# Kernel optimization log

Hardware: AMD Instinct MI355X
Metric: run time of the kernel (lower is better)

## Reference

```python
"""Hybrid decoder trunk: DEPTH pre-norm residual layers over x (BATCH, SEQ, D_MODEL) -> (BATCH, SEQ, D_MODEL).
Even layers: one combined input projection feeding two parallel head groups, (A) sliding-window GQA with
learned per-head attention sinks and (B) differential attention. Their head outputs are concatenated and
passed through one output projection. Odd layers: (C) stick-breaking attention over all heads.
Every layer is followed by a gated FFN with a causal depthwise conv (width 3). One T5 relative-position bias
table (32 buckets x softmax heads) is shared by all layers and added to every softmax logit (A and B);
stick-breaking uses no positional encoding. A final RMSNorm is applied at the end.
"""
import math
import jax, jax.numpy as jnp
from jax import lax

D_MODEL = 1024
BATCH = 16
SEQ = 4096
DEPTH = 4

HEAD_DIM = 64
BLOCK = 128
A_HEADS = D_MODEL // (2 * HEAD_DIM)
A_KV_HEADS = 2
A_GROUP = A_HEADS // A_KV_HEADS
WINDOW = 128
B_HEADS = D_MODEL // (4 * HEAD_DIM)
B_VDIM = 2 * HEAD_DIM
C_HEADS = D_MODEL // HEAD_DIM
N_BUCKETS = 32
MAX_EXACT = N_BUCKETS // 2
MAX_DISTANCE = 128
SOFT_HEADS = A_HEADS + B_HEADS
A_Q = A_HEADS * HEAD_DIM
A_KV = A_KV_HEADS * HEAD_DIM
B_QK = B_HEADS * 2 * HEAD_DIM
B_V = B_HEADS * B_VDIM
EVEN_IN = A_Q + 2 * A_KV + 2 * B_QK + B_V
EVEN_OUT = A_Q + B_V
EVEN_SPLITS = [A_Q, A_Q + A_KV, A_Q + 2 * A_KV, A_Q + 2 * A_KV + B_QK, A_Q + 2 * A_KV + 2 * B_QK]
C_WIDTH = C_HEADS * HEAD_DIM
ODD_IN = 3 * C_WIDTH
D_FF = 2816
CONV_W = 3
N_EVEN = (DEPTH + 1) // 2
N_ODD = DEPTH // 2
EPS = 1e-6
SCALE = HEAD_DIM ** -0.5


def rms_norm(x, g):
    x32 = x.astype(jnp.float32)
    y = x32 * lax.rsqrt(jnp.mean(x32 * x32, axis=-1, keepdims=True) + EPS)
    return (y * g.astype(jnp.float32)).astype(x.dtype)


def t5_bucket(dist):
    """Causal T5 bucket of distance t - s (int32 >= 0 where used)."""
    n = jnp.maximum(dist, 0)
    nf = jnp.maximum(n, 1).astype(jnp.float32)
    large = MAX_EXACT + (jnp.log(nf / MAX_EXACT) / math.log(MAX_DISTANCE / MAX_EXACT)
                         * (N_BUCKETS - MAX_EXACT)).astype(jnp.int32)
    large = jnp.minimum(large, N_BUCKETS - 1)
    return jnp.where(n < MAX_EXACT, n, large)


def sliding_window_sink_attention(q, k, v, sinks, bias_table):
    """q: (B,S,A_HEADS,d); k,v: (B,S,A_KV_HEADS,d); sinks: (A_HEADS,). Returns (B,S,A_Q)."""
    bsz, seq = q.shape[:2]
    nb = seq // BLOCK
    qb = q.reshape(bsz, nb, BLOCK, A_KV_HEADS, A_GROUP, HEAD_DIM)

    def band(t):
        tb = t.reshape(bsz, nb, BLOCK, A_KV_HEADS, HEAD_DIM)
        prev = jnp.concatenate([jnp.zeros_like(tb[:, :1]), tb[:, :-1]], axis=1)
        return jnp.concatenate([prev, tb], axis=2)

    kb, vb = band(k), band(v)
    qi = jnp.arange(BLOCK)[:, None]
    kj = jnp.arange(2 * BLOCK)[None, :]
    dist = qi + BLOCK - kj
    in_window = (dist >= 0) & (dist < WINDOW)
    blk = jnp.arange(nb)[:, None, None]
    valid = in_window[None] & (blk * BLOCK - BLOCK + kj[None] >= 0)
    bias = bias_table[t5_bucket(dist)]
    bias = bias.reshape(BLOCK, 2 * BLOCK, A_KV_HEADS, A_GROUP).transpose(2, 3, 0, 1)
    s = jnp.einsum('bnqhgd,bnkhd->bnhgqk', qb, kb).astype(jnp.float32) * SCALE + bias
    s = jnp.where(valid[None, :, None, None], s, -jnp.inf)
    sink = sinks.astype(jnp.float32).reshape(A_KV_HEADS, A_GROUP)[None, None, :, :, None, None]
    m = jnp.maximum(jnp.max(s, axis=-1, keepdims=True), sink)
    p = jnp.exp(s - m)
    w = p / (jnp.sum(p, axis=-1, keepdims=True) + jnp.exp(sink - m))
    o = jnp.einsum('bnhgqk,bnkhd->bnqhgd', w.astype(v.dtype), vb)
    return o.reshape(bsz, seq, A_Q)


def differential_attention(q1, q2, k1, k2, v, lam, lambda_init, bias_table, gain):
    """q*,k*: (B,S,B_HEADS,d); v: (B,S,B_HEADS,2d). Causal; swept in query blocks. Returns (B,S,B_V)."""
    bsz, seq = q1.shape[:2]
    nb = seq // BLOCK
    kpos = jnp.arange(seq)

    def block(i):
        start = i * BLOCK
        qpos = start + jnp.arange(BLOCK)
        dist = qpos[:, None] - kpos[None, :]
        causal = dist >= 0
        bias = bias_table[t5_bucket(dist)].transpose(2, 0, 1)

        def probs(q, k):
            qb = lax.dynamic_slice_in_dim(q, start, BLOCK, axis=1)
            s = jnp.einsum('bqhd,bkhd->bhqk', qb, k).astype(jnp.float32) * SCALE + bias
            return jax.nn.softmax(jnp.where(causal, s, -jnp.inf), axis=-1)

        w = probs(q1, k1) - lam * probs(q2, k2)
        return jnp.einsum('bhqk,bkhe->bqhe', w.astype(v.dtype), v)

    o = lax.map(block, jnp.arange(nb))
    o = o.transpose(1, 0, 2, 3, 4).reshape(bsz, seq, B_HEADS, B_VDIM)
    o = rms_norm(o, gain) * (1.0 - lambda_init)
    return o.reshape(bsz, seq, B_V)


def stick_breaking_attention(q, k, v):
    """q,k,v: (B,S,C_HEADS,d). A[t,s] = beta_ts * prod_{s<j<t}(1-beta_tj), s < t. Returns (B,S,C_WIDTH)."""
    bsz, seq = q.shape[:2]
    nb = seq // BLOCK
    kpos = jnp.arange(seq)

    def block(i):
        start = i * BLOCK
        qb = lax.dynamic_slice_in_dim(q, start, BLOCK, axis=1)
        qpos = start + jnp.arange(BLOCK)
        strict = (qpos[:, None] - kpos[None, :]) > 0
        z = jnp.einsum('bqhd,bkhd->bhqk', qb, k).astype(jnp.float32) * SCALE
        log_beta = jax.nn.log_sigmoid(z)
        log_1m_beta = jnp.where(strict, log_beta - z, 0.0)
        later = lax.cumsum(log_1m_beta, axis=3, reverse=True) - log_1m_beta
        a = jnp.where(strict, jnp.exp(log_beta + later), 0.0)
        return jnp.einsum('bhqk,bkhd->bqhd', a.astype(v.dtype), v)

    o = lax.map(block, jnp.arange(nb))
    return o.transpose(1, 0, 2, 3, 4).reshape(bsz, seq, C_WIDTH)


def conv_gated_ffn(h, w_up, w_conv, b_conv, w_down):
    """h: (B,S,D). Up-projection -> causal depthwise conv (width 3) -> SiLU gate -> down-projection."""
    seq = h.shape[1]
    u = h @ w_up
    up = jnp.pad(u, ((0, 0), (CONV_W - 1, 0), (0, 0)))
    u = sum(up[:, tap:tap + seq] * w_conv[tap] for tap in range(CONV_W)) + b_conv
    gate, val = jnp.split(u, 2, axis=-1)
    return (jax.nn.silu(gate) * val) @ w_down


def setup_inputs(seed: int = 0) -> dict:
    key = jax.random.key(seed)
    ks = jax.random.split(key, 22)

    def nrm(k, shape, scale):
        return jax.random.normal(k, shape, jnp.float32) * scale

    return {
        "x": nrm(ks[0], (BATCH, SEQ, D_MODEL), 1.0),
        "rel_bias": nrm(ks[1], (N_BUCKETS, SOFT_HEADS), 0.5),
        "norm_mix": 1.0 + nrm(ks[2], (DEPTH, D_MODEL), 0.02),
        "norm_ffn": 1.0 + nrm(ks[3], (DEPTH, D_MODEL), 0.02),
        "norm_final": 1.0 + nrm(ks[4], (D_MODEL,), 0.02),
        "w_in_even": nrm(ks[5], (N_EVEN, D_MODEL, EVEN_IN), D_MODEL ** -0.5),
        "w_out_even": nrm(ks[6], (N_EVEN, EVEN_OUT, D_MODEL), EVEN_OUT ** -0.5),
        "sinks": nrm(ks[7], (N_EVEN, A_HEADS), 0.5),
        "lam_q1": nrm(ks[8], (N_EVEN, HEAD_DIM), 0.1),
        "lam_k1": nrm(ks[9], (N_EVEN, HEAD_DIM), 0.1),
        "lam_q2": nrm(ks[10], (N_EVEN, HEAD_DIM), 0.1),
        "lam_k2": nrm(ks[11], (N_EVEN, HEAD_DIM), 0.1),
        "diff_norm": 1.0 + nrm(ks[12], (N_EVEN, B_VDIM), 0.02),
        "w_in_odd": nrm(ks[13], (N_ODD, D_MODEL, ODD_IN), D_MODEL ** -0.5),
        "w_out_odd": nrm(ks[14], (N_ODD, C_WIDTH, D_MODEL), C_WIDTH ** -0.5),
        "ffn_up": nrm(ks[15], (DEPTH, D_MODEL, 2 * D_FF), D_MODEL ** -0.5),
        "ffn_conv": nrm(ks[16], (DEPTH, CONV_W, 2 * D_FF), CONV_W ** -0.5),
        "ffn_conv_b": nrm(ks[17], (DEPTH, 2 * D_FF), 0.02),
        "ffn_down": nrm(ks[18], (DEPTH, D_FF, D_MODEL), D_FF ** -0.5),
    }


def reference(x, rel_bias, norm_mix, norm_ffn, norm_final, w_in_even, w_out_even, sinks,
              lam_q1, lam_k1, lam_q2, lam_k2, diff_norm, w_in_odd, w_out_odd,
              ffn_up, ffn_conv, ffn_conv_b, ffn_down):
    bsz, seq = x.shape[:2]
    for layer in range(DEPTH):
        h = rms_norm(x, norm_mix[layer])
        if layer % 2 == 0:
            e = layer // 2
            proj = h @ w_in_even[e]
            aq, ak, av, bq, bk, bv = jnp.split(proj, EVEN_SPLITS, axis=-1)
            aq = aq.reshape(bsz, seq, A_HEADS, HEAD_DIM)
            ak = ak.reshape(bsz, seq, A_KV_HEADS, HEAD_DIM)
            av = av.reshape(bsz, seq, A_KV_HEADS, HEAD_DIM)
            oa = sliding_window_sink_attention(aq, ak, av, sinks[e], rel_bias[:, :A_HEADS])
            bq = bq.reshape(bsz, seq, B_HEADS, 2, HEAD_DIM)
            bk = bk.reshape(bsz, seq, B_HEADS, 2, HEAD_DIM)
            bv = bv.reshape(bsz, seq, B_HEADS, B_VDIM)
            lambda_init = 0.8 - 0.6 * math.exp(-0.3 * layer)
            lam = (jnp.exp(jnp.sum(lam_q1[e].astype(jnp.float32) * lam_k1[e].astype(jnp.float32)))
                   - jnp.exp(jnp.sum(lam_q2[e].astype(jnp.float32) * lam_k2[e].astype(jnp.float32)))
                   + lambda_init)
            ob = differential_attention(bq[..., 0, :], bq[..., 1, :], bk[..., 0, :], bk[..., 1, :], bv,
                                        lam, lambda_init, rel_bias[:, A_HEADS:], diff_norm[e])
            x = x + jnp.concatenate([oa, ob], axis=-1) @ w_out_even[e]
        else:
            o = layer // 2
            cq, ck, cv = jnp.split(h @ w_in_odd[o], 3, axis=-1)
            shp = (bsz, seq, C_HEADS, HEAD_DIM)
            oc = stick_breaking_attention(cq.reshape(shp), ck.reshape(shp), cv.reshape(shp))
            x = x + oc @ w_out_odd[o]
        h = rms_norm(x, norm_ffn[layer])
        x = x + conv_gated_ffn(h, ffn_up[layer], ffn_conv[layer], ffn_conv_b[layer], ffn_down[layer])
    return rms_norm(x, norm_final)
```

## Files before the change

### kernel.hip

```cpp
#include <hip/hip_runtime.h>
#include <hip/hip_cooperative_groups.h>
#include <cstdio>
#include <cstdint>
namespace cg = cooperative_groups;
namespace pg8 {
#define PG8_LAS __attribute__((address_space(3)))
typedef unsigned short bf16_t;
typedef short bf16x8 __attribute__((ext_vector_type(8)));
typedef float f32x4 __attribute__((ext_vector_type(4)));
typedef unsigned u32x4 __attribute__((ext_vector_type(4)));
constexpr int BM = 256, BK = 64, HALF = 128, HTB = HALF * BK * 2  , STAGE_BYTES = 8 * HTB, NXCD = 8, WGM = 8;

__host__ __device__ __forceinline__ int lds_byte(int r, int c) { const int st = (r >> 4) * 2 + (c >> 5), rr = r & 15, cc = c & 31, ob = rr * 64 + cc * 2; return st * 1024 + (ob ^ (((ob >> 9) & 1) << 5)); }
__host__ __device__ __forceinline__ void stage_rc(int b, int& R, int& C) { const int st = b / 1024, sb = b % 1024, swz = sb ^ (((sb >> 9) & 1) << 5); R = (st >> 1) * 16 + swz / 64; C = (st & 1) * 32 + (swz % 64) / 2; }
__host__ __device__ __forceinline__ int perm32(int rho) { const int n = rho >> 4, i = rho & 15; return 8 * (i >> 2) + 4 * n + (i & 3); }

struct Unit { int pm, pn; };
struct Gemm { const bf16_t* A; const bf16_t* Bt; int M, N, K; };

struct StaticOrder {
    int nM, nN, nwg, G, c;
    __host__ __device__ void init(int M, int N, int G_, int c_) { nM = M / BM; nN = N / BM; nwg = nM * nN; G = G_; c = c_; }
    __host__ __device__ bool next(int i, Unit& u) const {
        const long L = (long)i * G + c; if (L >= nwg) return false;
        int wgid = (int)L; { const int q = nwg / NXCD, r = nwg % NXCD, xcd = wgid % NXCD, off = wgid / NXCD; wgid = (xcd < r ? xcd * (q + 1) : r * (q + 1) + (xcd - r) * q) + off; }
        const int nig = WGM * nN, gid = wgid / nig, fm = gid * WGM, gsz = (nM - fm) < WGM ? (nM - fm) : WGM;
        u.pm = fm + ((wgid % nig) % gsz); u.pn = (wgid % nig) / gsz; return true;
    }
    __device__ __forceinline__ void a_ready(const Unit&) const {}
    __device__ __forceinline__ void done(const Unit&) const {}
};

__device__ __forceinline__ unsigned cvt_pk_bf16(float lo, float hi) { unsigned r; asm volatile("v_cvt_pk_bf16_f32 %0, %1, %2" : "=v"(r) : "v"(lo), "v"(hi)); return r; }
typedef float f32x2 __attribute__((ext_vector_type(2)));
typedef unsigned u32x2 __attribute__((ext_vector_type(2)));
constexpr float RMS_EPS = 1e-6f;
struct EpiScaleBf16 {
    static constexpr bool PERM = true, AFTER_DRAIN = false;
    bf16_t* O; int ldc; const float* ssq;
    __device__ __forceinline__ void operator()(const f32x4 (&acc)[2][2][4][2], const Unit& u, int wr, int wc, int fr, int fq) const {
        const int row0 = u.pm * BM + wr * 64 + fr, col0 = u.pn * BM + wc * 32 + 8 * fq;
        f32x4 part[2][4];
#pragma unroll
        for (int ai = 0; ai < 2; ++ai)
#pragma unroll
            for (int m = 0; m < 4; ++m) part[ai][m] = *(const f32x4*)(ssq + (size_t)(row0 + ai * HALF + m * 16) * 16 + fq * 4);
#pragma unroll
        for (int ai = 0; ai < 2; ++ai)
#pragma unroll
            for (int m = 0; m < 4; ++m) { const int row = row0 + ai * HALF + m * 16; bf16_t* rowp = O + (size_t)row * ldc + col0;
                float t = (part[ai][m][0] + part[ai][m][1]) + (part[ai][m][2] + part[ai][m][3]);
                t += __shfl_xor(t, 16); t += __shfl_xor(t, 32);
                const float rs = __builtin_amdgcn_rsqf(t * (1.0f / 1024.0f) + RMS_EPS);
#pragma unroll
                for (int bj = 0; bj < 2; ++bj) { const f32x4 v0 = acc[ai][bj][m][0] * rs, v1 = acc[ai][bj][m][1] * rs;
                    u32x4 w; w.x = cvt_pk_bf16(v0[0], v0[1]); w.y = cvt_pk_bf16(v0[2], v0[3]); w.z = cvt_pk_bf16(v1[0], v1[1]); w.w = cvt_pk_bf16(v1[2], v1[3]);
                    *(u32x4*)(rowp + bj * HALF) = w; } }
    }
};
struct EpiResid {
    static constexpr bool PERM = false, AFTER_DRAIN = false;
    const float* base; float* out; bf16_t* xb; float* ssq;
    __device__ __forceinline__ void operator()(const f32x4 (&acc)[2][2][4][2], const Unit& u, int wr, int wc, int fr, int fq) const {
        const int col0 = u.pn * BM + wc * 32 + 4 * fq;
        const size_t off0 = (size_t)(u.pm * BM + wr * 64 + fr) * 1024 + col0;
        f32x4 nx[2][2];
#pragma unroll
        for (int bj = 0; bj < 2; ++bj)
#pragma unroll
            for (int n = 0; n < 2; ++n) nx[bj][n] = *(const f32x4*)(base + off0 + bj * HALF + n * 16);
#pragma unroll
        for (int g = 0; g < 8; ++g) { const int ai = g >> 2, m = g & 3; const int row = u.pm * BM + ai * HALF + wr * 64 + m * 16 + fr; const size_t off = (size_t)row * 1024 + col0; float q = 0.f;
            f32x4 cu[2][2];
#pragma unroll
            for (int bj = 0; bj < 2; ++bj)
#pragma unroll
                for (int n = 0; n < 2; ++n) cu[bj][n] = nx[bj][n];
            if (g < 7) { const size_t offn = off0 + (size_t)(((g + 1) >> 2) * HALF + ((g + 1) & 3) * 16) * 1024;
#pragma unroll
                for (int bj = 0; bj < 2; ++bj)
#pragma unroll
                    for (int n = 0; n < 2; ++n) nx[bj][n] = *(const f32x4*)(base + offn + bj * HALF + n * 16); }
#pragma unroll
            for (int bj = 0; bj < 2; ++bj)
#pragma unroll
                for (int n = 0; n < 2; ++n) { const f32x4 o = cu[bj][n] + acc[ai][bj][m][n];
                    *(f32x4*)(out + off + bj * HALF + n * 16) = o; q += (o[0] * o[0] + o[1] * o[1]) + (o[2] * o[2] + o[3] * o[3]);
                    u32x2 w; w.x = cvt_pk_bf16(o[0], o[1]); w.y = cvt_pk_bf16(o[2], o[3]); *(u32x2*)(xb + off + bj * HALF + n * 16) = w; }
            q += __shfl_xor(q, 16); q += __shfl_xor(q, 32);
            if (fq == 0) ssq[(size_t)row * 16 + u.pn * 4 + wc] = q;
            asm volatile("" ::: "memory"); }
    }
};
template <class Epi, class Sched, bool ALIGN_EPI = false, bool SP2 = false>
__device__ __forceinline__ void gemm_phase(PG8_LAS unsigned char* lds, const Gemm g, const Sched& S, const Epi& E) {
    int tid_ = threadIdx.x; asm volatile("" : "+v"(tid_));
    const int tid = tid_, wid = __builtin_amdgcn_readfirstlane(tid >> 6), lane = tid & 63, wr = wid >> 2, wc = wid & 3, fr = lane & 15, fq = lane >> 4;
    const int K = g.K, nt = K / BK;
    unsigned voffA[2], voffB[2];
#pragma unroll
    for (int i = 0; i < 2; ++i) { int R, C; stage_rc(tid * 16 + i * 8192, R, C); const int Rb = Epi::PERM ? ((R & ~31) + perm32(R & 31)) : R;
        voffA[i] = (unsigned)(R * K + C) * 2u; voffB[i] = (unsigned)(Rb * K + C) * 2u; }
    const size_t kstep = (size_t)(BK * 2);
    const size_t hstep = (size_t)HALF * K * 2;
    const size_t tstep = 2 * hstep;
    const unsigned ldsw = (unsigned)wid * 1024u;
    const int aoff = lds_byte(wr * 64 + fr, fq * 8), boff = lds_byte(wc * 32 + fr, fq * 8);
#define PG8_SA(b, h) (((b) * 2 + (h)) * HTB)
#define PG8_SB(b, h) ((4 + (b) * 2 + (h)) * HTB)
#define PG8_STAGE(bufoff, gbase, voff) do { _Pragma("unroll") for (int _i = 0; _i < 2; ++_i) \
        __builtin_amdgcn_global_load_lds((const unsigned*)((const char*)(gbase) + (voff)[_i]), (PG8_LAS unsigned*)(lds + (bufoff) + ldsw + _i * 8192), 16, 0, 0); } while (0)
#define PG8_LDA(dst, b, h) do { _Pragma("unroll") for (int m = 0; m < 4; ++m) _Pragma("unroll") for (int k = 0; k < 2; ++k) dst[m][k] = *(const PG8_LAS bf16x8*)(lds + PG8_SA(b, h) + aoff + m * 2048 + k * 1024); } while (0)
#define PG8_LDB(dst, b, h) do { _Pragma("unroll") for (int n = 0; n < 2; ++n) _Pragma("unroll") for (int k = 0; k < 2; ++k) dst[n][k] = *(const PG8_LAS bf16x8*)(lds + PG8_SB(b, h) + boff + n * 2048 + k * 1024); } while (0)
#define PG8_MMA(ai, bj, At, Bt) do { __builtin_amdgcn_s_setprio(1); _Pragma("unroll") for (int m = 0; m < 4; ++m) _Pragma("unroll") for (int n = 0; n < 2; ++n) _Pragma("unroll") for (int k = 0; k < 2; ++k) \
        acc[ai][bj][m][n] = __builtin_amdgcn_mfma_f32_16x16x32_bf16(Bt[n][k], At[m][k], acc[ai][bj][m][n], 0, 0, 0); __builtin_amdgcn_s_setprio(0); } while (0)
#define PG8_WAIT_V(n) asm volatile("s_waitcnt vmcnt(" #n ")" ::: "memory")
#define PG8_WAIT_L(n) asm volatile("s_waitcnt lgkmcnt(" #n ")" ::: "memory")
#define PG8_BAR __builtin_amdgcn_s_barrier()
#define PG8_SCHED __builtin_amdgcn_sched_barrier(0)
    Unit cur, nxt; int ui = 0;
    if (!S.next(0, cur)) return;
    f32x4 acc[2][2][4][2];
#pragma unroll
    for (int a = 0; a < 2; ++a)
#pragma unroll
        for (int b = 0; b < 2; ++b)
#pragma unroll
            for (int m = 0; m < 4; ++m)
#pragma unroll
                for (int n = 0; n < 2; ++n) acc[a][b][m][n] = (f32x4){0.f, 0.f, 0.f, 0.f};
    bf16x8 At[4][2], B0[2][2], B1[2][2];
    const char* cA = (const char*)g.A + (size_t)cur.pm * tstep; const char* cB = (const char*)g.Bt + (size_t)cur.pn * tstep;
    S.a_ready(cur);
    if constexpr (SP2) {
        PG8_STAGE(PG8_SB(0, 0), cB, voffB); PG8_STAGE(PG8_SB(0, 1), cB + hstep, voffB); PG8_STAGE(PG8_SA(0, 0), cA, voffA); PG8_STAGE(PG8_SA(0, 1), cA + hstep, voffA);
        if (wr == 1) PG8_BAR;
        PG8_WAIT_V(2); PG8_BAR;
        PG8_STAGE(PG8_SB(1, 0), cB + kstep, voffB); PG8_STAGE(PG8_SA(1, 0), cA + kstep, voffA); PG8_STAGE(PG8_SB(1, 1), cB + hstep + kstep, voffB);
        PG8_WAIT_V(6); PG8_BAR;
    } else {
        PG8_STAGE(PG8_SB(0, 0), cB, voffB); PG8_STAGE(PG8_SA(0, 0), cA, voffA); PG8_STAGE(PG8_SB(0, 1), cB + hstep, voffB); PG8_STAGE(PG8_SA(0, 1), cA + hstep, voffA);
        if (wr == 1) PG8_BAR;
        PG8_WAIT_V(4); PG8_BAR;
        PG8_STAGE(PG8_SB(1, 0), cB + kstep, voffB); PG8_STAGE(PG8_SA(1, 0), cA + kstep, voffA); PG8_STAGE(PG8_SB(1, 1), cB + hstep + kstep, voffB);
        PG8_WAIT_V(6); PG8_BAR;
    }
    for (;;) {
        const bool has_next = S.next(ui + 1, nxt);
        const char* nA = has_next ? (const char*)g.A + (size_t)nxt.pm * tstep : cA; const char* nB = has_next ? (const char*)g.Bt + (size_t)nxt.pn * tstep : cB;
        for (int t = 0; t < nt; t += 2) {
            const bool last = (t == nt - 2);
            const char* a1 = cA + (size_t)(t + 1) * kstep;
            const char* a2 = last ? nA : cA + (size_t)(t + 2) * kstep; const char* b2 = last ? nB : cB + (size_t)(t + 2) * kstep;
            const char* a3 = a2 + kstep; const char* b3 = b2 + kstep;
            if (last && has_next) S.a_ready(nxt);
            if constexpr (SP2) {
            PG8_LDB(B0, 0, 0); PG8_LDB(B1, 0, 1); PG8_SCHED; PG8_LDA(At, 0, 0); PG8_STAGE(PG8_SA(1, 1), a1 + hstep, voffA);
            PG8_WAIT_V(8); PG8_WAIT_L(0); PG8_BAR; PG8_MMA(0, 0, At, B0); PG8_MMA(0, 1, At, B1); PG8_BAR; PG8_SCHED;
            PG8_LDA(At, 0, 1); PG8_STAGE(PG8_SB(0, 0), b2, voffB); PG8_STAGE(PG8_SB(0, 1), b2 + hstep, voffB); PG8_STAGE(PG8_SA(0, 0), a2, voffA);
            PG8_WAIT_V(8); PG8_WAIT_L(0); PG8_BAR; PG8_MMA(1, 0, At, B0); PG8_MMA(1, 1, At, B1); PG8_BAR; PG8_SCHED;
            PG8_LDB(B0, 1, 0); PG8_LDB(B1, 1, 1); PG8_SCHED; PG8_LDA(At, 1, 0); PG8_STAGE(PG8_SA(0, 1), a2 + hstep, voffA);
            PG8_WAIT_V(8); PG8_WAIT_L(0); PG8_BAR; PG8_MMA(0, 0, At, B0); PG8_MMA(0, 1, At, B1); PG8_BAR; PG8_SCHED;
            PG8_LDA(At, 1, 1); PG8_STAGE(PG8_SB(1, 0), b3, voffB); PG8_STAGE(PG8_SB(1, 1), b3 + hstep, voffB); PG8_STAGE(PG8_SA(1, 0), a3, voffA);
            PG8_WAIT_V(8); PG8_WAIT_L(0); PG8_BAR; PG8_MMA(1, 0, At, B0); PG8_MMA(1, 1, At, B1); PG8_BAR; PG8_SCHED;
            } else {
            PG8_LDB(B0, 0, 0); PG8_SCHED; PG8_LDA(At, 0, 0); PG8_STAGE(PG8_SA(1, 1), a1 + hstep, voffA);
            PG8_WAIT_L(8); PG8_BAR; PG8_WAIT_L(0); PG8_MMA(0, 0, At, B0); PG8_BAR; PG8_SCHED;
            PG8_LDB(B1, 0, 1); PG8_STAGE(PG8_SB(0, 0), b2, voffB);
            PG8_BAR; PG8_WAIT_L(0); PG8_MMA(0, 1, At, B1); PG8_BAR;
            PG8_LDA(At, 0, 1); PG8_STAGE(PG8_SA(0, 0), a2, voffA);
            PG8_BAR; PG8_WAIT_L(0); PG8_MMA(1, 0, At, B0); PG8_BAR; PG8_SCHED;
            PG8_STAGE(PG8_SB(0, 1), b2 + hstep, voffB);
            PG8_WAIT_V(6); PG8_BAR; PG8_MMA(1, 1, At, B1); PG8_BAR;
            PG8_LDB(B0, 1, 0); PG8_SCHED; PG8_LDA(At, 1, 0); PG8_STAGE(PG8_SA(0, 1), a2 + hstep, voffA);
            PG8_WAIT_L(8); PG8_BAR; PG8_WAIT_L(0); PG8_MMA(0, 0, At, B0); PG8_BAR; PG8_SCHED;
            PG8_LDB(B1, 1, 1); PG8_STAGE(PG8_SB(1, 0), b3, voffB);
            PG8_BAR; PG8_WAIT_L(0); PG8_MMA(0, 1, At, B1); PG8_BAR;
            PG8_LDA(At, 1, 1); PG8_STAGE(PG8_SA(1, 0), a3, voffA);
            PG8_BAR; PG8_WAIT_L(0); PG8_MMA(1, 0, At, B0); PG8_BAR; PG8_SCHED;
            PG8_STAGE(PG8_SB(1, 1), b3 + hstep, voffB);
            PG8_WAIT_V(6); PG8_BAR; PG8_MMA(1, 1, At, B1); PG8_BAR;
            }
        }
        if constexpr (ALIGN_EPI) { if (wr == 0) PG8_BAR; }
        if constexpr (!Epi::AFTER_DRAIN) { E(acc, cur, wr, wc, fr, fq); S.done(cur); }
        if (!has_next) break;
#pragma unroll
        for (int a = 0; a < 2; ++a)
#pragma unroll
            for (int b = 0; b < 2; ++b)
#pragma unroll
                for (int m = 0; m < 4; ++m)
#pragma unroll
                    for (int n = 0; n < 2; ++n) acc[a][b][m][n] = (f32x4){0.f, 0.f, 0.f, 0.f};
        cur = nxt; cA = nA; cB = nB; ++ui;
        if constexpr (ALIGN_EPI) { if (wr == 1) PG8_BAR; }
    }
    PG8_WAIT_V(0);
    if constexpr (!ALIGN_EPI) { if (wr == 0) PG8_BAR; }
    PG8_BAR;
    if constexpr (Epi::AFTER_DRAIN) { E.fused(acc, cur, wr, wc, fr, fq, lds, wid, lane); S.done(cur); }
#undef PG8_SA
#undef PG8_SB
#undef PG8_STAGE
#undef PG8_LDA
#undef PG8_LDB
#undef PG8_MMA
#undef PG8_WAIT_V
#undef PG8_WAIT_L
#undef PG8_BAR
#undef PG8_SCHED
}
}
namespace att {
#define ALAS __attribute__((address_space(3)))
typedef unsigned short bf16_t;
typedef short bf16x8 __attribute__((ext_vector_type(8)));
typedef float f32x16 __attribute__((ext_vector_type(16)));
typedef float f32x4 __attribute__((ext_vector_type(4)));
typedef unsigned u32x4 __attribute__((ext_vector_type(4)));
typedef unsigned u32x2 __attribute__((ext_vector_type(2)));
constexpr int KROW = 144;
constexpr int KBUF = 64 * KROW;
constexpr int VBUF = 128 * KROW;
constexpr int L_K = 0, L_V = 2 * KBUF, L_BT = L_V + 2 * VBUF, L_END = L_BT + 512;
constexpr float LOG2E = 1.4426950408889634f;
constexpr float QSCALE = 0.125f * 1.4426950408889634f;
#define CR(r) (((r) & 3) + 8 * ((r) >> 2))
__device__ __forceinline__ unsigned cvtpk(float lo, float hi) { unsigned r; asm volatile("v_cvt_pk_bf16_f32 %0, %1, %2" : "=v"(r) : "v"(lo), "v"(hi)); return r; }
__device__ __forceinline__ float ex2(float x) { return __builtin_amdgcn_exp2f(x); }
__device__ __forceinline__ float rcpf_(float x) { return __builtin_amdgcn_rcpf(x); }

template <int DV> struct Pref { u32x4 k; u32x4 v[DV / 64]; };

template <int DV> __device__ __forceinline__ void tile_load(Pref<DV>& pf, const bf16_t* Kp, const bf16_t* Vp, int pitch, int kt, int tid) {
    const int krow = tid >> 3, kc = (tid & 7) * 8;
    pf.k = *(const u32x4*)(Kp + (size_t)(kt * 64 + krow) * pitch + kc);
#pragma unroll
    for (int i = 0; i < DV / 64; ++i) { const int vrow = tid & 63, vc = ((tid >> 6) + 8 * i) * 8;
        pf.v[i] = *(const u32x4*)(Vp + (size_t)(kt * 64 + vrow) * pitch + vc); }
}
template <int DV> __device__ __forceinline__ void tile_store(const Pref<DV>& pf, ALAS unsigned char* kbuf, ALAS unsigned char* vbuf, int tid) {
    const int krow = tid >> 3, kc = (tid & 7) * 8;
    *(ALAS u32x4*)(kbuf + krow * KROW + kc * 2) = pf.k;
#pragma unroll
    for (int i = 0; i < DV / 64; ++i) { const int vrow = tid & 63, vc = ((tid >> 6) + 8 * i) * 8;
        const int kk = vrow & 15, pos = (vrow & ~15) + 8 * ((kk >> 2) & 1) + (kk & 3) + 4 * (kk >> 3);
        ALAS unsigned char* d = vbuf + vc * KROW + pos * 2;
#pragma unroll
        for (int j = 0; j < 8; ++j) { const unsigned w = pf.v[i][j >> 1]; *(ALAS unsigned short*)(d + j * KROW) = (unsigned short)((j & 1) ? (w >> 16) : (w & 0xffffu)); } }
}

template <int DV> __device__ __forceinline__ void pv_slab(const ALAS unsigned char* vbuf, int s, u32x4 w, f32x16 (&o)[DV / 32], int l32, int hi) {
    const bf16x8 pfr = __builtin_bit_cast(bf16x8, w);
#pragma unroll
    for (int db = 0; db < DV / 32; ++db) {
        const bf16x8 vf = *(const ALAS bf16x8*)(vbuf + (db * 32 + l32) * KROW + s * 32 + hi * 16);
        o[db] = __builtin_amdgcn_mfma_f32_32x32x16_bf16(vf, pfr, o[db], 0, 0, 0); }
    if (DV > 64) __builtin_amdgcn_sched_barrier(0);
}

template <int MODE, int DV, bool MASKED>
__device__ __forceinline__ void tile_compute(const ALAS unsigned char* kbuf, const ALAS unsigned char* vbuf, const bf16x8 (&qf)[4], f32x16 (&o)[DV / 32],
                                             float& st_m, float& st_l, int lim, const ALAS float* btab, float cbias, int lane) {
    const int l32 = lane & 31, hi = lane >> 5;
    if constexpr (MODE == 0) {
        f32x16 p0, p1;
#pragma unroll
        for (int r = 0; r < 16; ++r) { p0[r] = 0.f; p1[r] = 0.f; }
        { const ALAS unsigned char* kb = kbuf + l32 * KROW + hi * 16;
#pragma unroll
          for (int d0 = 0; d0 < 4; ++d0) {
              const bf16x8 k0 = *(const ALAS bf16x8*)(kb + d0 * 32);
              const bf16x8 k1 = *(const ALAS bf16x8*)(kb + 32 * KROW + d0 * 32);
              p0 = __builtin_amdgcn_mfma_f32_32x32x16_bf16(k0, qf[d0], p0, 0, 0, 0);
              p1 = __builtin_amdgcn_mfma_f32_32x32x16_bf16(k1, qf[d0], p1, 0, 0, 0); } }
        __builtin_amdgcn_sched_barrier(0);
#pragma unroll
        for (int r = 0; r < 16; ++r) {
            float a = rcpf_(1.0f + ex2(p0[r])), b = rcpf_(1.0f + ex2(p1[r]));
            if (MASKED) { a = (CR(r) < lim) ? a : 1.0f; b = (CR(r) + 32 < lim) ? b : 1.0f; }
            p0[r] = a; p1[r] = b; }
        float g[8], hs[8], pr[8];
#pragma unroll
        for (int i = 0; i < 4; ++i) { g[i] = (p0[4 * i] * p0[4 * i + 1]) * (p0[4 * i + 2] * p0[4 * i + 3]); g[4 + i] = (p1[4 * i] * p1[4 * i + 1]) * (p1[4 * i + 2] * p1[4 * i + 3]); }
#pragma unroll
        for (int i = 0; i < 8; ++i) { const float h = __shfl_xor(g[i], 32); pr[i] = g[i] * h; hs[i] = hi ? 1.0f : h; }
        float T = st_m;
#pragma unroll
        for (int i = 7; i >= 0; --i) {
            float R = hs[i] * T; T = T * pr[i];
            if (i >= 4) { const int b = 4 * (i - 4);
                float R2 = R * p1[b + 3]; p1[b + 3] = R - R2; float R1 = R2 * p1[b + 2]; p1[b + 2] = R2 - R1; float R0 = R1 * p1[b + 1]; p1[b + 1] = R1 - R0; p1[b] = R0 - R0 * p1[b]; }
            else { const int b = 4 * i;
                float R2 = R * p0[b + 3]; p0[b + 3] = R - R2; float R1 = R2 * p0[b + 2]; p0[b + 2] = R2 - R1; float R0 = R1 * p0[b + 1]; p0[b + 1] = R1 - R0; p0[b] = R0 - R0 * p0[b]; }
        }
        st_m = T;
        __builtin_amdgcn_sched_barrier(0);
#pragma unroll
        for (int s = 0; s < 4; ++s) {
            u32x4 w;
            if (s == 0) { w.x = cvtpk(p0[0], p0[1]); w.y = cvtpk(p0[2], p0[3]); w.z = cvtpk(p0[4], p0[5]); w.w = cvtpk(p0[6], p0[7]); }
            else if (s == 1) { w.x = cvtpk(p0[8], p0[9]); w.y = cvtpk(p0[10], p0[11]); w.z = cvtpk(p0[12], p0[13]); w.w = cvtpk(p0[14], p0[15]); }
            else if (s == 2) { w.x = cvtpk(p1[0], p1[1]); w.y = cvtpk(p1[2], p1[3]); w.z = cvtpk(p1[4], p1[5]); w.w = cvtpk(p1[6], p1[7]); }
            else { w.x = cvtpk(p1[8], p1[9]); w.y = cvtpk(p1[10], p1[11]); w.z = cvtpk(p1[12], p1[13]); w.w = cvtpk(p1[14], p1[15]); }
            pv_slab<DV>(vbuf, s, w, o, l32, hi);
        }
    } else {
        const float NEG = -__builtin_inff();
#pragma unroll
        for (int hk = 0; hk < 2; ++hk) {
            f32x16 p;
#pragma unroll
            for (int r = 0; r < 16; ++r) p[r] = 0.f;
            { const ALAS unsigned char* kb = kbuf + (32 * hk + l32) * KROW + hi * 16;
#pragma unroll
              for (int d0 = 0; d0 < 4; ++d0) { const bf16x8 k0 = *(const ALAS bf16x8*)(kb + d0 * 32); p = __builtin_amdgcn_mfma_f32_32x32x16_bf16(k0, qf[d0], p, 0, 0, 0); } }
            __builtin_amdgcn_sched_barrier(0);
            if (MASKED) {
#pragma unroll
                for (int r = 0; r < 16; ++r) {
                    const int d0 = lim - 32 * hk - CR(r);
                    const float b0 = btab[min(max(d0, 0), 127)];
                    const bool v0 = (MODE == 2) ? ((unsigned)d0 < 128u) : (d0 >= 0);
                    p[r] = v0 ? p[r] + b0 : NEG; }
            } else {
#pragma unroll
                for (int r = 0; r < 16; ++r) p[r] += cbias;
            }
            float mt = fmaxf(p[0], p[1]);
#pragma unroll
            for (int r = 2; r < 16; ++r) mt = fmaxf(mt, p[r]);
            mt = fmaxf(mt, __shfl_xor(mt, 32));
            if (__any(mt > st_m)) {
                const float mn = fmaxf(st_m, mt), f = ex2(st_m - mn);
                st_l *= f; st_m = mn;
#pragma unroll
                for (int db = 0; db < DV / 32; ++db)
#pragma unroll
                    for (int r = 0; r < 16; ++r) o[db][r] *= f;
            }
            float s = 0.f;
#pragma unroll
            for (int r = 0; r < 16; ++r) { p[r] = ex2(p[r] - st_m); s += p[r]; }
            st_l += s;
            __builtin_amdgcn_sched_barrier(0);
#pragma unroll
            for (int s2 = 0; s2 < 2; ++s2) {
                u32x4 w; w.x = cvtpk(p[8 * s2], p[8 * s2 + 1]); w.y = cvtpk(p[8 * s2 + 2], p[8 * s2 + 3]); w.z = cvtpk(p[8 * s2 + 4], p[8 * s2 + 5]); w.w = cvtpk(p[8 * s2 + 6], p[8 * s2 + 7]);
                pv_slab<DV>(vbuf, 2 * hk + s2, w, o, l32, hi);
            }
        }
    }
}

template <int MODE, int DV>
__device__ __forceinline__ void attn_core(const bf16_t* Qp, const bf16_t* Kp, const bf16_t* Vp, int pitch, int q0, int kt0, int nt, int dir,
                                          ALAS unsigned char* lds, f32x16 (&o)[DV / 32], float& st_m, float& st_l) {
    int tid_ = threadIdx.x; asm volatile("" : "+v"(tid_));
    const int tid = tid_, lane = tid & 63, l32 = lane & 31, hi = lane >> 5, wid = __builtin_amdgcn_readfirstlane(tid >> 6);
    const int qw = q0 + 32 * wid, t = qw + l32;
    const ALAS float* btab = (const ALAS float*)(lds + L_BT);
    bf16x8 qf[4];
#pragma unroll
    for (int d0 = 0; d0 < 4; ++d0) qf[d0] = *(const bf16x8*)(Qp + (size_t)t * pitch + d0 * 16 + hi * 8);
#pragma unroll
    for (int db = 0; db < DV / 32; ++db)
#pragma unroll
        for (int r = 0; r < 16; ++r) o[db][r] = 0.f;
    st_m = (MODE == 0) ? 1.0f : -1e30f; st_l = 0.f;
    Pref<DV> pf;
    tile_load<DV>(pf, Kp, Vp, pitch, kt0, tid);
    tile_store<DV>(pf, lds + L_K, lds + L_V, tid);
    __syncthreads();
    const float cbias = (MODE == 1) ? btab[127] : 0.f;
    for (int it = 0; it < nt; ++it) {
        const int kt = kt0 + dir * it, cur = it & 1, kbase = kt * 64;
        if (it + 1 < nt) tile_load<DV>(pf, Kp, Vp, pitch, kt + dir, tid);
        const ALAS unsigned char* kb = lds + L_K + cur * KBUF; const ALAS unsigned char* vb = lds + L_V + cur * VBUF;
        const int lim = t - kbase - 4 * hi;
        if (MODE == 0) {
            if (kbase <= qw + 31) { if (kbase + 63 >= qw) tile_compute<0, DV, true>(kb, vb, qf, o, st_m, st_l, lim, btab, cbias, lane); else tile_compute<0, DV, false>(kb, vb, qf, o, st_m, st_l, lim, btab, cbias, lane); }
        } else if (MODE == 1) {
            if (kbase <= qw + 31) { if (qw - (kbase + 63) < 113) tile_compute<1, DV, true>(kb, vb, qf, o, st_m, st_l, lim, btab, cbias, lane); else tile_compute<1, DV, false>(kb, vb, qf, o, st_m, st_l, lim, btab, cbias, lane); }
        } else {
            if (kbase <= qw + 31 && kbase + 63 >= qw - 127) tile_compute<2, DV, true>(kb, vb, qf, o, st_m, st_l, lim, btab, cbias, lane);
        }
        if (it + 1 < nt) tile_store<DV>(pf, lds + L_K + (cur ^ 1) * KBUF, lds + L_V + (cur ^ 1) * VBUF, tid);
        if (MODE == 0) {
            if (!__syncthreads_or(st_m != 0.0f)) break;
        } else __syncthreads();
    }
}
template <int DV> __device__ __forceinline__ void store_ot(const f32x16 (&o)[DV / 32], bf16_t* orow, int hi) {
#pragma unroll
    for (int db = 0; db < DV / 32; ++db)
#pragma unroll
        for (int rg = 0; rg < 4; ++rg) { u32x2 w; w.x = cvtpk(o[db][4 * rg], o[db][4 * rg + 1]); w.y = cvtpk(o[db][4 * rg + 2], o[db][4 * rg + 3]);
            *(u32x2*)(orow + 32 * db + 8 * rg + 4 * hi) = w; }
}
}
#ifndef REP_INPROJ
#define REP_INPROJ 1
#endif
#ifndef REP_DIFF
#define REP_DIFF 1
#endif
#ifndef REP_SWA
#define REP_SWA 1
#endif
#ifndef REP_SB
#define REP_SB 1
#endif
#ifndef REP_UP
#define REP_UP 1
#endif
#ifndef REP_CONV
#define REP_CONV 1
#endif
#ifndef PH_DIFF
#define PH_DIFF 1
#endif
#ifndef PH_SWA
#define PH_SWA 1
#endif
#ifndef PH_SB
#define PH_SB 1
#endif
#ifndef PH_CONV
#define PH_CONV 1
#endif
#define LAS __attribute__((address_space(3)))
typedef unsigned short bf16;
typedef float f32x4 __attribute__((ext_vector_type(4)));
typedef unsigned v4u __attribute__((ext_vector_type(4)));
typedef unsigned v2u __attribute__((ext_vector_type(2)));
constexpr int NWAVES = 8;
constexpr int SEQ = 4096, NB = 16, MTOK = NB * SEQ, DM = 1024, DFF = 2816, DUP = 2 * DFF;
constexpr int EVEN_IN = 2304, ODD_IN = 3072;
constexpr size_t MiB = 1u << 20;
constexpr size_t WS_SSQ = 1 * MiB;
constexpr size_t WS_WINE = 8 * MiB, WS_WOUTE = 17 * MiB, WS_WINO = 21 * MiB, WS_WOUTO = 33 * MiB, WS_WUP = 37 * MiB, WS_WDN = 81 * MiB;
constexpr size_t WS_XB = 104 * MiB, WS_R = 232 * MiB;
constexpr size_t WS_PROJ = WS_R, WS_AO = WS_R + 384 * MiB, WS_U = WS_R, WS_G = WS_R + 352 * MiB;
constexpr int LDS_BYTES = 147456, LDS_MISC = 139264;
constexpr int HALF_ROWS = MTOK / 2;

struct Args {
    const float* x; const float* rel_bias; const float* norm_mix; const float* norm_ffn; const float* norm_final;
    const float* w_in_even; const float* w_out_even; const float* sinks; const float* lam_q1; const float* lam_k1; const float* lam_q2; const float* lam_k2;
    const float* diff_norm; const float* w_in_odd; const float* w_out_odd; const float* ffn_up; const float* ffn_conv; const float* ffn_conv_b; const float* ffn_down;
    float* out; unsigned char* ws;
};

__device__ const unsigned char T5B[128] = {0, 1, 2, 3, 4, 5, 6, 7, 8, 9, 10, 11, 12, 13, 14, 15, 16, 16, 16, 17, 17, 18, 18, 18, 19, 19, 19, 20, 20, 20, 20, 21, 21, 21, 21, 22, 22, 22, 22, 22, 23, 23, 23, 23, 23, 23, 24, 24, 24, 24, 24, 24, 25, 25, 25, 25, 25, 25, 25, 26, 26, 26, 26, 26, 26, 26, 26, 27, 27, 27, 27, 27, 27, 27, 27, 27, 27, 28, 28, 28, 28, 28, 28, 28, 28, 28, 28, 29, 29, 29, 29, 29, 29, 29, 29, 29, 29, 29, 29, 30, 30, 30, 30, 30, 30, 30, 30, 30, 30, 30, 30, 30, 30, 31, 31, 31, 31, 31, 31, 31, 31, 31, 31, 31, 31, 31, 31, 31};

__device__ __forceinline__ float wave_sum(float v) {
#pragma unroll
    for (int o = 1; o < 64; o <<= 1) v += __shfl_xor(v, o);
    return v;
}
__device__ __forceinline__ unsigned f2bf(float f) { unsigned u = __builtin_bit_cast(unsigned, f); return (u + 0x7fffu + ((u >> 16) & 1u)) >> 16; }
__device__ __forceinline__ unsigned pk2(float lo, float hi) { return f2bf(lo) | (f2bf(hi) << 16); }

__device__ __forceinline__ void transpose_item(const float* W, int K, int N, bf16* WT, const float* gk, int a0, int a1, int b0, int b1, float cs, LAS float* scr, int item, int lane) {
    const int nblk = N / 32, kb = item / nblk, nb = item % nblk, k0 = 64 * kb, n0 = 32 * nb;
    const int nn = n0 + (lane & 31);
    const float csc = ((nn >= a0 && nn < a1) || (nn >= b0 && nn < b1)) ? cs : 1.0f;
#pragma unroll 8
    for (int i = 0; i < 32; ++i) { const int kk = 2 * i + (lane >> 5); const float gv = gk ? gk[k0 + kk] : 1.0f; scr[kk * 33 + (lane & 31)] = W[(size_t)(k0 + kk) * N + nn] * (gv * csc); }
    asm volatile("s_waitcnt lgkmcnt(0)" ::: "memory");
    const int c = lane & 7;
#pragma unroll
    for (int j = 0; j < 4; ++j) { const int n = (lane >> 3) + 8 * j; const LAS float* s = scr + (8 * c) * 33 + n;
        v4u o; o.x = pk2(s[0 * 33], s[1 * 33]); o.y = pk2(s[2 * 33], s[3 * 33]); o.z = pk2(s[4 * 33], s[5 * 33]); o.w = pk2(s[6 * 33], s[7 * 33]);
        *(v4u*)(WT + (size_t)(n0 + n) * K + k0 + 8 * c) = o; }
    asm volatile("s_waitcnt lgkmcnt(0)" ::: "memory");
}

#define XB_TMO      128
#define XB_XCNT(j)  (256  + 64 * (j))
#define XB_XSUB(j)  (1280 + 64 * (j))
#define XB_XGEN(j)  (2304 + 64 * (j))
#define XB_TOP      3328
#define XB_TOPGEN   3392
#define XCD_BAR_WORDS 3456
#define XB_SPIN_CAP (1u << 18)

__device__ __forceinline__ unsigned xb_ld(unsigned* p)              { return __hip_atomic_load(p, __ATOMIC_RELAXED, __HIP_MEMORY_SCOPE_AGENT); }
__device__ __forceinline__ unsigned xb_add(unsigned* p, unsigned v) { return __hip_atomic_fetch_add(p, v, __ATOMIC_RELAXED, __HIP_MEMORY_SCOPE_AGENT); }
__device__ __forceinline__ unsigned xb_xcc_id() { return (unsigned)__builtin_amdgcn_s_getreg((3 << 11) | 20) & 0xFu; }
#define XB_SPIN(cond, bar) do { unsigned _sp = 0; while (cond) { __builtin_amdgcn_s_sleep(1); \
    if ((++_sp & 255u) == 0u) { if (xb_ld(&(bar)[XB_TMO])) break; if (_sp > XB_SPIN_CAP) { atomicAdd(&(bar)[XB_TMO], 1u); break; } } } } while (0)

struct XcdBarrier {
    unsigned* bar; unsigned x;
    volatile LAS unsigned* st;
};

__device__ __forceinline__ XcdBarrier xcd_barrier_post(unsigned* bar, volatile LAS unsigned* st) {
    XcdBarrier b; b.bar = bar; b.x = xb_xcc_id(); b.st = st;
    if (threadIdx.x == 0) (void)xb_add(&bar[XB_XCNT(b.x)], 1u);
    return b;
}
__device__ __forceinline__ void xcd_barrier_complete(unsigned* bar, unsigned x, unsigned& nloc, unsigned& nx) {
    const unsigned G = gridDim.x * gridDim.y * gridDim.z;
    unsigned sum, cnt, mine, sp = 0u;
    for (;;) {
        sum = 0u; cnt = 0u; mine = 0u;
#pragma unroll
        for (unsigned j = 0; j < 16; ++j) { const unsigned c = xb_ld(&bar[XB_XCNT(j)]); sum += c; cnt += (c > 0u) ? 1u : 0u; mine = (j == x) ? c : mine; }
        if (sum == G) break;
        __builtin_amdgcn_s_sleep(1);
        if ((++sp & 255u) == 0u) { if (xb_ld(&bar[XB_TMO])) break; if (sp > XB_SPIN_CAP) { atomicAdd(&bar[XB_TMO], 1u); break; } }
    }
    nloc = mine > 0u ? mine : 1u; nx = cnt > 0u ? cnt : 1u;
}

__device__ __forceinline__ void xcd_barrier(const XcdBarrier& b) {
    asm volatile("s_waitcnt vmcnt(0)" ::: "memory");
    __syncthreads();
    if (threadIdx.x == 0) {
        unsigned* bar = b.bar;
        __builtin_amdgcn_s_waitcnt(0);
        unsigned nloc = b.st[0], nx = b.st[1];
        if (nloc == 0u) { xcd_barrier_complete(bar, b.x, nloc, nx); b.st[0] = nloc; b.st[1] = nx; }
        const unsigned old = xb_add(&bar[XB_XSUB(b.x)], 1u);
        const unsigned gen = old / nloc;
        if (old + 1u == (gen + 1u) * nloc) {
            __builtin_amdgcn_fence(__ATOMIC_RELEASE, "agent");
            asm volatile("s_waitcnt vmcnt(0)" ::: "memory");
            const unsigned og = xb_add(&bar[XB_TOP], 1u);
            const unsigned tg = og / nx;
            if (og + 1u == (tg + 1u) * nx) xb_add(&bar[XB_TOPGEN], 1u);
            else XB_SPIN(xb_ld(&bar[XB_TOPGEN]) == tg, bar);
            __builtin_amdgcn_fence(__ATOMIC_ACQUIRE, "agent");
            xb_add(&bar[XB_XGEN(b.x)], 1u);
            asm volatile("s_waitcnt vmcnt(0)" ::: "memory");
        } else {
            XB_SPIN(xb_ld(&bar[XB_XGEN(b.x)]) == gen, bar);
            __builtin_amdgcn_fence(__ATOMIC_ACQUIRE, "agent");
            asm volatile("s_waitcnt vmcnt(0)" ::: "memory");
        }
    }
    __syncthreads();
}

__global__ void __launch_bounds__(NWAVES * 64, 2) mega_fwd(Args a) {
    extern __shared__ __attribute__((aligned(16))) unsigned char lds_raw[];
    cg::grid_group grid = cg::this_grid();
    LAS unsigned char* lds = (LAS unsigned char*)lds_raw;
    const int tid = threadIdx.x, lane = tid & 63, wave = __builtin_amdgcn_readfirstlane(tid >> 6);
    const int G = gridDim.x, bx = blockIdx.x;
    const int gw = bx * NWAVES + wave, NGW = G * NWAVES;
    unsigned char* ws = a.ws;
    float* ssq = (float*)(ws + WS_SSQ);
    bf16* xb = (bf16*)(ws + WS_XB);
    bf16* proj = (bf16*)(ws + WS_PROJ);
    bf16* ao = (bf16*)(ws + WS_AO);
    bf16* ubuf = (bf16*)(ws + WS_U);
    bf16* gbuf = (bf16*)(ws + WS_G);

    if (bx == 0) for (int i = tid; i < XCD_BAR_WORDS; i += NWAVES * 64) ((unsigned*)ws)[i] = 0u;
    if (tid < 2) ((LAS unsigned*)(lds + LDS_MISC))[tid] = 0u;
    {
        LAS float* scr = (LAS float*)(lds + wave * 16384);
        constexpr int I_INE = 16 * (EVEN_IN / 32), I_OUT = 16 * 32, I_INO = 16 * (ODD_IN / 32), I_UP = 16 * (DUP / 32), I_DN = (DFF / 64) * 32;
        constexpr int NITEMS = 2 * I_INE + 2 * I_OUT + 2 * I_INO + 2 * I_OUT + 4 * I_UP + 4 * I_DN;
        for (int it = gw; it < NITEMS; it += NGW) {
            int r = it;
            if (r < 2 * I_INE) { const int e = r / I_INE; r -= e * I_INE;
                transpose_item(a.w_in_even + (size_t)e * DM * EVEN_IN, DM, EVEN_IN, (bf16*)(ws + WS_WINE) + (size_t)e * EVEN_IN * DM, a.norm_mix + (2 * e) * DM, 0, 512, 768, 1280, att::QSCALE, scr, r, lane); continue; }
            r -= 2 * I_INE;
            if (r < 2 * I_OUT) { const int e = r / I_OUT; r -= e * I_OUT;
                transpose_item(a.w_out_even + (size_t)e * DM * DM, DM, DM, (bf16*)(ws + WS_WOUTE) + (size_t)e * DM * DM, nullptr, 0, 0, 0, 0, 1.f, scr, r, lane); continue; }
            r -= 2 * I_OUT;
            if (r < 2 * I_INO) { const int e = r / I_INO; r -= e * I_INO;
                transpose_item(a.w_in_odd + (size_t)e * DM * ODD_IN, DM, ODD_IN, (bf16*)(ws + WS_WINO) + (size_t)e * ODD_IN * DM, a.norm_mix + (2 * e + 1) * DM, 0, 1024, 0, 0, att::QSCALE, scr, r, lane); continue; }
            r -= 2 * I_INO;
            if (r < 2 * I_OUT) { const int e = r / I_OUT; r -= e * I_OUT;
                transpose_item(a.w_out_odd + (size_t)e * DM * DM, DM, DM, (bf16*)(ws + WS_WOUTO) + (size_t)e * DM * DM, nullptr, 0, 0, 0, 0, 1.f, scr, r, lane); continue; }
            r -= 2 * I_OUT;
            if (r < 4 * I_UP) { const int e = r / I_UP; r -= e * I_UP;
                transpose_item(a.ffn_up + (size_t)e * DM * DUP, DM, DUP, (bf16*)(ws + WS_WUP) + (size_t)e * DUP * DM, a.norm_ffn + e * DM, 0, 0, 0, 0, 1.f, scr, r, lane); continue; }
            r -= 4 * I_UP;
            { const int e = r / I_DN; r -= e * I_DN;
                transpose_item(a.ffn_down + (size_t)e * DFF * DM, DFF, DM, (bf16*)(ws + WS_WDN) + (size_t)e * DM * DFF, nullptr, 0, 0, 0, 0, 1.f, scr, r, lane); }
        }
        for (int m = gw; m < MTOK; m += NGW) {
            const f32x4* xr = (const f32x4*)(a.x + (size_t)m * DM) + lane; f32x4 v[4]; float s = 0.f;
#pragma unroll
            for (int j = 0; j < 4; ++j) { v[j] = xr[64 * j]; s += (v[j][0] * v[j][0] + v[j][1] * v[j][1]) + (v[j][2] * v[j][2] + v[j][3] * v[j][3]); }
            s = wave_sum(s);
            v2u* o8 = (v2u*)(xb + (size_t)m * DM) + lane;
#pragma unroll
            for (int j = 0; j < 4; ++j) { v2u w; w.x = pk2(v[j][0], v[j][1]); w.y = pk2(v[j][2], v[j][3]); o8[64 * j] = w; }
            if (lane < 16) ssq[(size_t)m * 16 + lane] = (lane == 0) ? s : 0.f;
        }
    }
    grid.sync();
    const XcdBarrier xbar = xcd_barrier_post((unsigned*)ws, (volatile LAS unsigned*)(lds + LDS_MISC));

    for (int layer = 0; layer < 4; ++layer) {
        const int e = layer >> 1; const bool even = (layer & 1) == 0;
        const float* xold = (layer == 0) ? a.x : a.out;
        {
            const int N = even ? EVEN_IN : ODD_IN;
            const bf16* wt = even ? (const bf16*)(ws + WS_WINE) + (size_t)e * EVEN_IN * DM : (const bf16*)(ws + WS_WINO) + (size_t)e * ODD_IN * DM;
            pg8::Gemm g{xb, wt, MTOK, N, DM}; pg8::StaticOrder S; S.init(MTOK, N, G, bx);
            pg8::EpiScaleBf16 E{proj, N, ssq};
            for (int rep_ = 0; rep_ < REP_INPROJ; ++rep_)
            pg8::gemm_phase<pg8::EpiScaleBf16, pg8::StaticOrder, true, true>(lds, g, S, E);
        }
        xcd_barrier(xbar);
        if (even) {
            int tq = threadIdx.x; asm volatile("" : "+v"(tq)); const int tid = tq, lane = tq & 63, l32 = lane & 31, hi = lane >> 5;
            float lam, one_m_li;
            { const float li = (layer == 0) ? 0.2f : 0.47071301839f;
              const float s1 = wave_sum(a.lam_q1[e * 64 + lane] * a.lam_k1[e * 64 + lane]), s2 = wave_sum(a.lam_q2[e * 64 + lane] * a.lam_k2[e * 64 + lane]);
              lam = __expf(s1) - __expf(s2) + li; lam = __builtin_bit_cast(float, __builtin_amdgcn_readfirstlane(__builtin_bit_cast(int, lam))); one_m_li = 1.0f - li; }
            LAS float* btab = (LAS float*)(lds + att::L_BT);

#if PH_DIFF
            for (int rep_ = 0; rep_ < REP_DIFF; ++rep_)
            for (int uidx = bx; uidx < 1024; uidx += G) {
                const int j = uidx >> 8, c = uidx & 255, bh = c >> 2, s = c & 3, b = bh >> 2, h = bh & 3;
                const int qb = (j == 0) ? s : (j == 1) ? 7 - s : (j == 2) ? 8 + s : 15 - s;
                if (tid < 128) btab[tid] = a.rel_bias[T5B[tid] * 12 + 8 + h] * att::LOG2E;
                const bf16* base = proj + (size_t)b * SEQ * EVEN_IN;
                const int q0 = qb * 256, nt = 4 * qb + 4, t = q0 + 32 * wave + l32;
                att::f32x16 o2[4]; float m2, l2; LAS unsigned* o1s = (LAS unsigned*)(lds + 57344 + wave * 8192) + lane;
                { float m1, l1;
                  att::attn_core<1, 128>(base + 768 + h * 128, base + 1280 + h * 128, base + 1792 + h * 128, EVEN_IN, q0, 0, nt, 1, lds, o2, m1, l1);
                  const float inv = __builtin_amdgcn_rcpf(l1 + __shfl_xor(l1, 32));
#pragma unroll
                  for (int db = 0; db < 4; ++db)
#pragma unroll
                      for (int k = 0; k < 8; ++k) o1s[(db * 8 + k) * 64] = att::cvtpk(o2[db][2 * k] * inv, o2[db][2 * k + 1] * inv); }
                att::attn_core<1, 128>(base + 768 + h * 128 + 64, base + 1280 + h * 128 + 64, base + 1792 + h * 128, EVEN_IN, q0, 0, nt, 1, lds, o2, m2, l2);
                { const float inv = lam * __builtin_amdgcn_rcpf(l2 + __shfl_xor(l2, 32)); float ss = 0.f;
#pragma unroll
                  for (int db = 0; db < 4; ++db)
#pragma unroll
                      for (int r = 0; r < 16; ++r) { const unsigned w = o1s[(db * 8 + (r >> 1)) * 64]; const float a1 = __uint_as_float((r & 1) ? (w & 0xffff0000u) : (w << 16));
                          const float v = a1 - inv * o2[db][r]; o2[db][r] = v; ss += v * v; }
                  ss += __shfl_xor(ss, 32);
                  const float rs = __builtin_amdgcn_rsqf(ss * (1.0f / 128.0f) + 1e-6f) * one_m_li;
                  const float* gn = a.diff_norm + e * 128;
#pragma unroll
                  for (int db = 0; db < 4; ++db)
#pragma unroll
                      for (int rg = 0; rg < 4; ++rg) { const f32x4 gv = *(const f32x4*)(gn + 32 * db + 8 * rg + 4 * hi);
#pragma unroll
                          for (int k = 0; k < 4; ++k) o2[db][4 * rg + k] *= rs * gv[k]; } }
                att::store_ot<128>(o2, ao + ((size_t)b * SEQ + t) * DM + 512 + h * 128, hi);
            }
#endif
#if PH_SWA
            for (int rep_ = 0; rep_ < REP_SWA; ++rep_)
            for (int uidx = bx; uidx < 2048; uidx += G) {
                const int qb = uidx & 15, qh = (uidx >> 4) & 7, b = uidx >> 7, kvh = qh >> 2;
                if (tid < 128) btab[tid] = a.rel_bias[T5B[tid] * 12 + qh] * att::LOG2E;
                const bf16* base = proj + (size_t)b * SEQ * EVEN_IN;
                const int q0 = qb * 256, t = q0 + 32 * wave + l32;
                const int kt0 = (qb * 4 - 2 > 0) ? qb * 4 - 2 : 0, nt = qb * 4 + 4 - kt0;
                att::f32x16 o[2]; float m, l;
                att::attn_core<2, 64>(base + qh * 64, base + 512 + kvh * 64, base + 640 + kvh * 64, EVEN_IN, q0, kt0, nt, 1, lds, o, m, l);
                const float sk = a.sinks[e * 8 + qh] * att::LOG2E;
                const float inv = __builtin_amdgcn_rcpf(l + __shfl_xor(l, 32) + __builtin_amdgcn_exp2f(sk - m));
#pragma unroll
                for (int db = 0; db < 2; ++db)
#pragma unroll
                    for (int r = 0; r < 16; ++r) o[db][r] *= inv;
                att::store_ot<64>(o, ao + ((size_t)b * SEQ + t) * DM + qh * 64, hi);
            }
#endif
        } else {
#if PH_SB
            int tq = threadIdx.x; asm volatile("" : "+v"(tq)); const int lane = tq & 63, l32 = lane & 31, hi = lane >> 5;
            for (int rep_ = 0; rep_ < REP_SB; ++rep_)
            for (int uidx = bx; uidx < 4096; uidx += G) {
                const int bh = uidx & 255, qb = 15 - (uidx >> 8), b = bh >> 4, h = bh & 15;
                const bf16* base = proj + (size_t)b * SEQ * ODD_IN;
                const int q0 = qb * 256, nt = 4 * qb + 4, t = q0 + 32 * wave + l32;
                att::f32x16 o[2]; float P, dummy;
                att::attn_core<0, 64>(base + h * 64, base + 1024 + h * 64, base + 2048 + h * 64, ODD_IN, q0, nt - 1, nt, -1, lds, o, P, dummy);
                att::store_ot<64>(o, ao + ((size_t)b * SEQ + t) * DM + h * 64, hi);
            }
#endif
        }
        xcd_barrier(xbar);
        {
            const bf16* wt = even ? (const bf16*)(ws + WS_WOUTE) + (size_t)e * DM * DM : (const bf16*)(ws + WS_WOUTO) + (size_t)e * DM * DM;
            pg8::Gemm g{ao, wt, MTOK, DM, DM}; pg8::StaticOrder S; S.init(MTOK, DM, G, bx);
            pg8::EpiResid E{xold, a.out, xb, ssq};
            pg8::gemm_phase<pg8::EpiResid, pg8::StaticOrder, true, true>(lds, g, S, E);
        }
        xcd_barrier(xbar);
        const bf16* wup = (const bf16*)(ws + WS_WUP) + (size_t)layer * DUP * DM;
        const bf16* wdn = (const bf16*)(ws + WS_WDN) + (size_t)layer * DM * DFF;
        for (int half = 0; half < 2; ++half) {
            const size_t r0 = (size_t)half * HALF_ROWS;
            {
                pg8::Gemm g{xb + r0 * DM, wup, HALF_ROWS, DUP, DM}; pg8::StaticOrder S; S.init(HALF_ROWS, DUP, G, bx);
                pg8::EpiScaleBf16 E{ubuf, DUP, ssq + r0 * 16};
                for (int rep_ = 0; rep_ < REP_UP; ++rep_)
                pg8::gemm_phase<pg8::EpiScaleBf16, pg8::StaticOrder, true, true>(lds, g, S, E);
            }
            xcd_barrier(xbar);
#if PH_CONV
            {
                const float* cw = a.ffn_conv + (size_t)layer * 3 * DUP; const float* cb = a.ffn_conv_b + (size_t)layer * DUP;
                constexpr int NCC = 6, NRC = HALF_ROWS / 32;
                int tq = threadIdx.x; asm volatile("" : "+v"(tq)); const int lane = tq & 63;
                for (int rep_ = 0; rep_ < REP_CONV; ++rep_)
                for (int it = gw; it < NCC * NRC; it += NGW) {
                    const int cc = it % NCC, rc = it / NCC, cgp = cc * 64 + lane;
                    if (cgp < DFF / 8) {
                        const int col = cgp * 8, row0 = rc * 32;
                        float wg[3][8], wv[3][8], bg[8], bv[8];
#pragma unroll
                        for (int tp = 0; tp < 3; ++tp)
#pragma unroll
                            for (int k = 0; k < 8; k += 4) { const f32x4 t1 = *(const f32x4*)(cw + tp * DUP + col + k), t2 = *(const f32x4*)(cw + tp * DUP + DFF + col + k);
#pragma unroll
                                for (int q = 0; q < 4; ++q) { wg[tp][k + q] = t1[q]; wv[tp][k + q] = t2[q]; } }
#pragma unroll
                        for (int k = 0; k < 8; k += 4) { const f32x4 t1 = *(const f32x4*)(cb + col + k), t2 = *(const f32x4*)(cb + DFF + col + k);
#pragma unroll
                            for (int q = 0; q < 4; ++q) { bg[k + q] = t1[q]; bv[k + q] = t2[q]; } }
                        float g2[8], g1[8], v2[8], v1[8];
                        const bool head = (row0 % SEQ) == 0;
                        {
                            v4u a2 = {0, 0, 0, 0}, a1 = {0, 0, 0, 0}, c2 = {0, 0, 0, 0}, c1 = {0, 0, 0, 0};
                            if (!head) { const bf16* up = ubuf + (size_t)(row0 - 2) * DUP + col; a2 = *(const v4u*)up; c2 = *(const v4u*)(up + DFF); a1 = *(const v4u*)(up + DUP); c1 = *(const v4u*)(up + DUP + DFF); }
#pragma unroll
                            for (int k = 0; k < 8; ++k) { const int sh = (k & 1) * 16;
                                g2[k] = __uint_as_float(((a2[k >> 1] >> sh) & 0xffffu) << 16); g1[k] = __uint_as_float(((a1[k >> 1] >> sh) & 0xffffu) << 16);
                                v2[k] = __uint_as_float(((c2[k >> 1] >> sh) & 0xffffu) << 16); v1[k] = __uint_as_float(((c1[k >> 1] >> sh) & 0xffffu) << 16); }
                        }
                        for (int r = 0; r < 32; ++r) {
                            const bf16* up = ubuf + (size_t)(row0 + r) * DUP + col;
                            const v4u a0 = *(const v4u*)up, c0 = *(const v4u*)(up + DFF);
                            float res[8];
#pragma unroll
                            for (int k = 0; k < 8; ++k) { const int sh = (k & 1) * 16;
                                const float g0 = __uint_as_float(((a0[k >> 1] >> sh) & 0xffffu) << 16), v0 = __uint_as_float(((c0[k >> 1] >> sh) & 0xffffu) << 16);
                                const float gg = bg[k] + wg[0][k] * g2[k] + wg[1][k] * g1[k] + wg[2][k] * g0;
                                const float vv = bv[k] + wv[0][k] * v2[k] + wv[1][k] * v1[k] + wv[2][k] * v0;
                                const float sg = gg * __builtin_amdgcn_rcpf(1.0f + __builtin_amdgcn_exp2f(-gg * att::LOG2E));
                                res[k] = sg * vv; g2[k] = g1[k]; g1[k] = g0; v2[k] = v1[k]; v1[k] = v0; }
                            v4u w; w.x = pk2(res[0], res[1]); w.y = pk2(res[2], res[3]); w.z = pk2(res[4], res[5]); w.w = pk2(res[6], res[7]);
                            *(v4u*)(gbuf + (size_t)(row0 + r) * DFF + col) = w;
                        }
                    }
                }
            }
#endif
            xcd_barrier(xbar);
            {
                pg8::Gemm g{gbuf, wdn, HALF_ROWS, DM, DFF}; pg8::StaticOrder S; S.init(HALF_ROWS, DM, G, bx);
                pg8::EpiResid E{a.out + r0 * DM, a.out + r0 * DM, xb + r0 * DM, ssq + r0 * 16};
                pg8::gemm_phase<pg8::EpiResid, pg8::StaticOrder, true, true>(lds, g, S, E);
            }
            if (half == 1) xcd_barrier(xbar);
        }
    }
    { int tq = threadIdx.x; asm volatile("" : "+v"(tq)); const int lane = tq & 63;
    for (int m = gw; m < MTOK; m += NGW) {
        f32x4* xr = (f32x4*)(a.out + (size_t)m * DM) + lane; f32x4 v[4]; float s = 0.f;
#pragma unroll
        for (int j = 0; j < 4; ++j) { v[j] = xr[64 * j]; s += (v[j][0] * v[j][0] + v[j][1] * v[j][1]) + (v[j][2] * v[j][2] + v[j][3] * v[j][3]); }
        s = wave_sum(s);
        const float rs = __builtin_amdgcn_rsqf(s * (1.0f / DM) + 1e-6f);
#pragma unroll
        for (int j = 0; j < 4; ++j) { const f32x4 gv = *((const f32x4*)a.norm_final + lane + 64 * j); xr[64 * j] = v[j] * rs * gv; }
    } }
}

extern "C" void kernel_launch(void* const* d_in, const int* in_sizes, int n_in, void* d_out, int out_size, void* d_ws, size_t ws_size, hipStream_t stream) {
    static int grid = 0;
    if (grid == 0) {
        int dev = 0, cus = 0, per_cu = 0;
        (void)hipGetDevice(&dev);
        (void)hipDeviceGetAttribute(&cus, hipDeviceAttributeMultiprocessorCount, dev);
        (void)hipFuncSetAttribute((const void*)mega_fwd, hipFuncAttributeMaxDynamicSharedMemorySize, LDS_BYTES);
        (void)hipOccupancyMaxActiveBlocksPerMultiprocessor(&per_cu, (const void*)mega_fwd, NWAVES * 64, LDS_BYTES);
        if (per_cu < 1) per_cu = 1;
        grid = cus * per_cu;
        if (n_in != 19 || ws_size < 1024 * MiB) fprintf(stderr, "kernel_launch: unexpected n_in %d / ws %zu\n", n_in, ws_size);
    }
    Args a{};
    a.x = (const float*)d_in[0]; a.rel_bias = (const float*)d_in[1]; a.norm_mix = (const float*)d_in[2]; a.norm_ffn = (const float*)d_in[3]; a.norm_final = (const float*)d_in[4];
    a.w_in_even = (const float*)d_in[5]; a.w_out_even = (const float*)d_in[6]; a.sinks = (const float*)d_in[7]; a.lam_q1 = (const float*)d_in[8]; a.lam_k1 = (const float*)d_in[9];
    a.lam_q2 = (const float*)d_in[10]; a.lam_k2 = (const float*)d_in[11]; a.diff_norm = (const float*)d_in[12]; a.w_in_odd = (const float*)d_in[13]; a.w_out_odd = (const float*)d_in[14];
    a.ffn_up = (const float*)d_in[15]; a.ffn_conv = (const float*)d_in[16]; a.ffn_conv_b = (const float*)d_in[17]; a.ffn_down = (const float*)d_in[18];
    a.out = (float*)d_out; a.ws = (unsigned char*)d_ws;
    void* args[] = {&a};
    hipError_t err = hipLaunchCooperativeKernel((const void*)mega_fwd, dim3(grid), dim3(NWAVES * 64), args, LDS_BYTES, stream);
    if (err != hipSuccess) fprintf(stderr, "kernel_launch: cooperative launch failed: %s (grid %d)\n", hipGetErrorString(err), grid);
}
```

Measured before the change: 11.54 ms.

## Ping-pong softmax/MFMA schedule for SWA and diff attention with transposed V reads

Adds a new attention core in which two wave groups run QK, softmax and PV phases offset from each other under explicit barriers. This lets MFMA work from one group overlap softmax work in the other, and the next K/V tile is prefetched two steps ahead. V is now stored row-major in LDS and read with ds_read_tr16 transposed loads instead of scalar transposed stores. The running max is folded into the MFMA accumulator initialisation, and permlane32_swap replaces some shuffles. The residual GEMM epilogue switches to permuted columns with wider 128-bit stores. LDS use grows, which adds barrier overhead and may reduce occupancy.

```diff
diff --git a/kernel.hip b/kernel.hip
--- a/kernel.hip
+++ b/kernel.hip
@@ -59,34 +59,37 @@
     }
 };
 struct EpiResid {
-    static constexpr bool PERM = false, AFTER_DRAIN = false;
+    static constexpr bool PERM = true, AFTER_DRAIN = false;
     const float* base; float* out; bf16_t* xb; float* ssq;
     __device__ __forceinline__ void operator()(const f32x4 (&acc)[2][2][4][2], const Unit& u, int wr, int wc, int fr, int fq) const {
-        const int col0 = u.pn * BM + wc * 32 + 4 * fq;
+        const int col0 = u.pn * BM + wc * 32 + 8 * fq;
         const size_t off0 = (size_t)(u.pm * BM + wr * 64 + fr) * 1024 + col0;
-        f32x4 nx[2][2];
-#pragma unroll
-        for (int bj = 0; bj < 2; ++bj)
-#pragma unroll
-            for (int n = 0; n < 2; ++n) nx[bj][n] = *(const f32x4*)(base + off0 + bj * HALF + n * 16);
+        f32x4 nx[2][2][2];
+#pragma unroll
+        for (int g = 0; g < 2; ++g) { const size_t offn = off0 + (size_t)(g * 16) * 1024;
+#pragma unroll
+            for (int bj = 0; bj < 2; ++bj)
+#pragma unroll
+                for (int n = 0; n < 2; ++n) nx[g][bj][n] = *(const f32x4*)(base + offn + bj * HALF + n * 4); }
+        asm volatile("" ::: "memory");
 #pragma unroll
         for (int g = 0; g < 8; ++g) { const int ai = g >> 2, m = g & 3; const int row = u.pm * BM + ai * HALF + wr * 64 + m * 16 + fr; const size_t off = (size_t)row * 1024 + col0; float q = 0.f;
             f32x4 cu[2][2];
 #pragma unroll
             for (int bj = 0; bj < 2; ++bj)
 #pragma unroll
-                for (int n = 0; n < 2; ++n) cu[bj][n] = nx[bj][n];
-            if (g < 7) { const size_t offn = off0 + (size_t)(((g + 1) >> 2) * HALF + ((g + 1) & 3) * 16) * 1024;
+                for (int n = 0; n < 2; ++n) cu[bj][n] = nx[g & 1][bj][n];
+            if (g < 6) { const size_t offn = off0 + (size_t)(((g + 2) >> 2) * HALF + ((g + 2) & 3) * 16) * 1024;
 #pragma unroll
                 for (int bj = 0; bj < 2; ++bj)
 #pragma unroll
-                    for (int n = 0; n < 2; ++n) nx[bj][n] = *(const f32x4*)(base + offn + bj * HALF + n * 16); }
-#pragma unroll
-            for (int bj = 0; bj < 2; ++bj)
-#pragma unroll
-                for (int n = 0; n < 2; ++n) { const f32x4 o = cu[bj][n] + acc[ai][bj][m][n];
-                    *(f32x4*)(out + off + bj * HALF + n * 16) = o; q += (o[0] * o[0] + o[1] * o[1]) + (o[2] * o[2] + o[3] * o[3]);
-                    u32x2 w; w.x = cvt_pk_bf16(o[0], o[1]); w.y = cvt_pk_bf16(o[2], o[3]); *(u32x2*)(xb + off + bj * HALF + n * 16) = w; }
+                    for (int n = 0; n < 2; ++n) nx[g & 1][bj][n] = *(const f32x4*)(base + offn + bj * HALF + n * 4); }
+#pragma unroll
+            for (int bj = 0; bj < 2; ++bj) { const f32x4 o0 = cu[bj][0] + acc[ai][bj][m][0], o1 = cu[bj][1] + acc[ai][bj][m][1];
+                *(f32x4*)(out + off + bj * HALF) = o0; *(f32x4*)(out + off + bj * HALF + 4) = o1;
+                q += ((o0[0] * o0[0] + o0[1] * o0[1]) + (o0[2] * o0[2] + o0[3] * o0[3])) + ((o1[0] * o1[0] + o1[1] * o1[1]) + (o1[2] * o1[2] + o1[3] * o1[3]));
+                u32x4 w; w.x = cvt_pk_bf16(o0[0], o0[1]); w.y = cvt_pk_bf16(o0[2], o0[3]); w.z = cvt_pk_bf16(o1[0], o1[1]); w.w = cvt_pk_bf16(o1[2], o1[3]);
+                *(u32x4*)(xb + off + bj * HALF) = w; }
             q += __shfl_xor(q, 16); q += __shfl_xor(q, 32);
             if (fq == 0) ssq[(size_t)row * 16 + u.pn * 4 + wc] = q;
             asm volatile("" ::: "memory"); }
@@ -222,8 +225,11 @@
 typedef unsigned u32x2 __attribute__((ext_vector_type(2)));
 constexpr int KROW = 144;
 constexpr int KBUF = 64 * KROW;
-constexpr int VBUF = 128 * KROW;
+constexpr int VBUF = 64 * 320;
+template <int DV> struct VRow { static constexpr int B = (DV == 128) ? 320 : 192; };
 constexpr int L_K = 0, L_V = 2 * KBUF, L_BT = L_V + 2 * VBUF, L_END = L_BT + 512;
+constexpr int L_O1 = L_END;
+constexpr int L_QS = L_O1 + 65536;
 constexpr float LOG2E = 1.4426950408889634f;
 constexpr float QSCALE = 0.125f * 1.4426950408889634f;
 #define CR(r) (((r) & 3) + 8 * ((r) >> 2))
@@ -231,31 +237,36 @@
 __device__ __forceinline__ float ex2(float x) { return __builtin_amdgcn_exp2f(x); }
 __device__ __forceinline__ float rcpf_(float x) { return __builtin_amdgcn_rcpf(x); }
 
+typedef short v4i16_t __attribute__((ext_vector_type(4)));
+__device__ __forceinline__ v4i16_t vtr(const ALAS unsigned char* p) { return __builtin_amdgcn_ds_read_tr16_b64_v4i16((ALAS v4i16_t*)p); }
+template <int DV> __device__ __forceinline__ bf16x8 vfrag(const ALAS unsigned char* vb, int s, int db) {
+    const v4i16_t lo = vtr(vb + (16 * s) * VRow<DV>::B + 64 * db), hi4 = vtr(vb + (16 * s + 8) * VRow<DV>::B + 64 * db);
+    return __builtin_shufflevector(lo, hi4, 0, 1, 2, 3, 4, 5, 6, 7);
+}
+template <int DV> __device__ __forceinline__ int vtr_lane_off(int lane) { return (4 * (lane >> 5) + ((lane & 15) >> 2)) * VRow<DV>::B + (16 * ((lane >> 4) & 1) + 4 * (lane & 3)) * 2; }
+__device__ __forceinline__ float pair_max(float x) { auto rr = __builtin_amdgcn_permlane32_swap(__float_as_uint(x), __float_as_uint(x), false, false); return fmaxf(__uint_as_float(rr[0]), __uint_as_float(rr[1])); }
 template <int DV> struct Pref { u32x4 k; u32x4 v[DV / 64]; };
 
 template <int DV> __device__ __forceinline__ void tile_load(Pref<DV>& pf, const bf16_t* Kp, const bf16_t* Vp, int pitch, int kt, int tid) {
     const int krow = tid >> 3, kc = (tid & 7) * 8;
     pf.k = *(const u32x4*)(Kp + (size_t)(kt * 64 + krow) * pitch + kc);
 #pragma unroll
-    for (int i = 0; i < DV / 64; ++i) { const int vrow = tid & 63, vc = ((tid >> 6) + 8 * i) * 8;
+    for (int i = 0; i < DV / 64; ++i) { const int c = tid + i * 512, vrow = c / (DV / 8), vc = (c % (DV / 8)) * 8;
         pf.v[i] = *(const u32x4*)(Vp + (size_t)(kt * 64 + vrow) * pitch + vc); }
 }
 template <int DV> __device__ __forceinline__ void tile_store(const Pref<DV>& pf, ALAS unsigned char* kbuf, ALAS unsigned char* vbuf, int tid) {
     const int krow = tid >> 3, kc = (tid & 7) * 8;
     *(ALAS u32x4*)(kbuf + krow * KROW + kc * 2) = pf.k;
 #pragma unroll
-    for (int i = 0; i < DV / 64; ++i) { const int vrow = tid & 63, vc = ((tid >> 6) + 8 * i) * 8;
-        const int kk = vrow & 15, pos = (vrow & ~15) + 8 * ((kk >> 2) & 1) + (kk & 3) + 4 * (kk >> 3);
-        ALAS unsigned char* d = vbuf + vc * KROW + pos * 2;
-#pragma unroll
-        for (int j = 0; j < 8; ++j) { const unsigned w = pf.v[i][j >> 1]; *(ALAS unsigned short*)(d + j * KROW) = (unsigned short)((j & 1) ? (w >> 16) : (w & 0xffffu)); } }
+    for (int i = 0; i < DV / 64; ++i) { const int c = tid + i * 512, vrow = c / (DV / 8), vc = (c % (DV / 8)) * 8;
+        *(ALAS u32x4*)(vbuf + vrow * VRow<DV>::B + vc * 2) = pf.v[i]; }
 }
 
 template <int DV> __device__ __forceinline__ void pv_slab(const ALAS unsigned char* vbuf, int s, u32x4 w, f32x16 (&o)[DV / 32], int l32, int hi) {
     const bf16x8 pfr = __builtin_bit_cast(bf16x8, w);
 #pragma unroll
     for (int db = 0; db < DV / 32; ++db) {
-        const bf16x8 vf = *(const ALAS bf16x8*)(vbuf + (db * 32 + l32) * KROW + s * 32 + hi * 16);
+        const bf16x8 vf = vfrag<DV>(vbuf + vtr_lane_off<DV>(l32 + 32 * hi), s, db);
         o[db] = __builtin_amdgcn_mfma_f32_32x32x16_bf16(vf, pfr, o[db], 0, 0, 0); }
     if (DV > 64) __builtin_amdgcn_sched_barrier(0);
 }
@@ -285,7 +296,8 @@
 #pragma unroll
         for (int i = 0; i < 4; ++i) { g[i] = (p0[4 * i] * p0[4 * i + 1]) * (p0[4 * i + 2] * p0[4 * i + 3]); g[4 + i] = (p1[4 * i] * p1[4 * i + 1]) * (p1[4 * i + 2] * p1[4 * i + 3]); }
 #pragma unroll
-        for (int i = 0; i < 8; ++i) { const float h = __shfl_xor(g[i], 32); pr[i] = g[i] * h; hs[i] = hi ? 1.0f : h; }
+        for (int i = 0; i < 8; ++i) { auto rr = __builtin_amdgcn_permlane32_swap(__float_as_uint(g[i]), __float_as_uint(g[i]), false, false);
+            pr[i] = __uint_as_float(rr[0]) * __uint_as_float(rr[1]); hs[i] = hi ? 1.0f : __uint_as_float(rr[1]); }
         float T = st_m;
 #pragma unroll
         for (int i = 7; i >= 0; --i) {
@@ -311,30 +323,36 @@
 #pragma unroll
         for (int hk = 0; hk < 2; ++hk) {
             f32x16 p;
-#pragma unroll
-            for (int r = 0; r < 16; ++r) p[r] = 0.f;
+            const bool fresh = (st_m == NEG);
+            const float mbase = fresh ? 0.f : st_m;
+            { const float ini = (MASKED ? 0.f : cbias) - mbase;
+#pragma unroll
+              for (int r = 0; r < 16; ++r) p[r] = ini; }
             { const ALAS unsigned char* kb = kbuf + (32 * hk + l32) * KROW + hi * 16;
 #pragma unroll
               for (int d0 = 0; d0 < 4; ++d0) { const bf16x8 k0 = *(const ALAS bf16x8*)(kb + d0 * 32); p = __builtin_amdgcn_mfma_f32_32x32x16_bf16(k0, qf[d0], p, 0, 0, 0); } }
-            __builtin_amdgcn_sched_barrier(0);
             if (MASKED) {
+                float bv[16];
+#pragma unroll
+                for (int r = 0; r < 16; ++r) { const int d0 = lim - 32 * hk - CR(r); bv[r] = btab[min(max(d0, 0), 127)]; }
+#pragma unroll
+                for (int r = 0; r < 16; ++r) asm volatile("" : "+v"(bv[r]));
 #pragma unroll
                 for (int r = 0; r < 16; ++r) {
                     const int d0 = lim - 32 * hk - CR(r);
-                    const float b0 = btab[min(max(d0, 0), 127)];
                     const bool v0 = (MODE == 2) ? ((unsigned)d0 < 128u) : (d0 >= 0);
-                    p[r] = v0 ? p[r] + b0 : NEG; }
-            } else {
-#pragma unroll
-                for (int r = 0; r < 16; ++r) p[r] += cbias;
+                    p[r] = v0 ? p[r] + bv[r] : NEG; }
             }
             float mt = fmaxf(p[0], p[1]);
 #pragma unroll
             for (int r = 2; r < 16; ++r) mt = fmaxf(mt, p[r]);
             mt = fmaxf(mt, __shfl_xor(mt, 32));
-            if (__any(mt > st_m)) {
-                const float mn = fmaxf(st_m, mt), f = ex2(st_m - mn);
-                st_l *= f; st_m = mn;
+            const bool need = fresh ? (mt > NEG) : (mt > 0.f);
+            if (__any(need)) {
+                const float dl = need ? mt : 0.f, f = fresh ? 1.0f : ex2(-dl);
+                st_l *= f; st_m = need ? mbase + dl : st_m;
+#pragma unroll
+                for (int r = 0; r < 16; ++r) p[r] -= dl;
 #pragma unroll
                 for (int db = 0; db < DV / 32; ++db)
 #pragma unroll
@@ -342,9 +360,8 @@
             }
             float s = 0.f;
 #pragma unroll
-            for (int r = 0; r < 16; ++r) { p[r] = ex2(p[r] - st_m); s += p[r]; }
+            for (int r = 0; r < 16; ++r) { p[r] = ex2(p[r]); s += p[r]; }
             st_l += s;
-            __builtin_amdgcn_sched_barrier(0);
 #pragma unroll
             for (int s2 = 0; s2 < 2; ++s2) {
                 u32x4 w; w.x = cvtpk(p[8 * s2], p[8 * s2 + 1]); w.y = cvtpk(p[8 * s2 + 2], p[8 * s2 + 3]); w.z = cvtpk(p[8 * s2 + 4], p[8 * s2 + 5]); w.w = cvtpk(p[8 * s2 + 6], p[8 * s2 + 7]);
@@ -368,7 +385,7 @@
     for (int db = 0; db < DV / 32; ++db)
 #pragma unroll
         for (int r = 0; r < 16; ++r) o[db][r] = 0.f;
-    st_m = (MODE == 0) ? 1.0f : -1e30f; st_l = 0.f;
+    st_m = (MODE == 0) ? 1.0f : -__builtin_inff(); st_l = 0.f;
     Pref<DV> pf;
     tile_load<DV>(pf, Kp, Vp, pitch, kt0, tid);
     tile_store<DV>(pf, lds + L_K, lds + L_V, tid);
@@ -376,7 +393,7 @@
     const float cbias = (MODE == 1) ? btab[127] : 0.f;
     for (int it = 0; it < nt; ++it) {
         const int kt = kt0 + dir * it, cur = it & 1, kbase = kt * 64;
-        if (it + 1 < nt) tile_load<DV>(pf, Kp, Vp, pitch, kt + dir, tid);
+        tile_load<DV>(pf, Kp, Vp, pitch, (it + 1 < nt) ? kt + dir : kt, tid);
         const ALAS unsigned char* kb = lds + L_K + cur * KBUF; const ALAS unsigned char* vb = lds + L_V + cur * VBUF;
         const int lim = t - kbase - 4 * hi;
         if (MODE == 0) {
@@ -392,6 +409,107 @@
         } else __syncthreads();
     }
 }
+template <int MODE, int DV>
+__device__ __forceinline__ void attn_core_pp(const bf16_t* Qp, const bf16_t* Kp, const bf16_t* Vp, int pitch, int q0, int kt0, int nt,
+                                             ALAS unsigned char* lds, f32x16 (&o)[DV / 32], float& st_m, float& st_l) {
+    int tid_ = threadIdx.x; asm volatile("" : "+v"(tid_));
+    const int tid = tid_, lane = tid & 63, l32 = lane & 31, hi = lane >> 5, wid = __builtin_amdgcn_readfirstlane(tid >> 6), grp = wid >> 2;
+    const int qw = q0 + 32 * wid, t = qw + l32;
+    const ALAS float* btab = (const ALAS float*)(lds + L_BT);
+    const float NEG = -__builtin_inff();
+    bf16x8 qf[4];
+#pragma unroll
+    for (int d0 = 0; d0 < 4; ++d0) qf[d0] = *(const bf16x8*)(Qp + (size_t)t * pitch + d0 * 16 + hi * 8);
+    ALAS unsigned char* qst = lds + L_QS + wid * 3072 + lane * 16;
+    if (DV == 128) {
+#pragma unroll
+        for (int d0 = 1; d0 < 4; ++d0) *(ALAS bf16x8*)(qst + (d0 - 1) * 1024) = qf[d0];
+    }
+#pragma unroll
+    for (int db = 0; db < DV / 32; ++db)
+#pragma unroll
+        for (int r = 0; r < 16; ++r) o[db][r] = 0.f;
+    st_m = NEG; st_l = 0.f;
+    Pref<DV> pf;
+    tile_load<DV>(pf, Kp, Vp, pitch, kt0, tid);
+    tile_store<DV>(pf, lds + L_K, lds + L_V, tid);
+    if (nt > 1) { tile_load<DV>(pf, Kp, Vp, pitch, kt0 + 1, tid); tile_store<DV>(pf, lds + L_K + KBUF, lds + L_V + VBUF, tid); }
+    tile_load<DV>(pf, Kp, Vp, pitch, kt0 + min(2, nt - 1), tid);
+    __syncthreads();
+    const float cbias = (MODE == 1) ? btab[127] : 0.f;
+    f32x16 p; u32x4 pw0, pw1;
+#pragma unroll
+    for (int r = 0; r < 16; ++r) p[r] = 0.f;
+    pw0 = (u32x4){0u, 0u, 0u, 0u}; pw1 = pw0;
+#define PP_MASKED(ti) ((MODE == 1) ? (qw - ((kt0 + (ti)) * 64 + 63) < 113) : true)
+#define PP_QK(ti, hk) do { \
+        const float mbase_ = (st_m == NEG) ? 0.f : st_m; const float ini_ = (PP_MASKED(ti) ? 0.f : cbias) - mbase_; \
+        _Pragma("unroll") for (int r = 0; r < 16; ++r) p[r] = ini_; \
+        const ALAS unsigned char* kb_ = lds + L_K + ((ti) & 1) * KBUF + (32 * (hk) + l32) * KROW + hi * 16; \
+        _Pragma("unroll") for (int d0 = 0; d0 < 4; ++d0) { const bf16x8 k0_ = *(const ALAS bf16x8*)(kb_ + d0 * 32); \
+            const bf16x8 qv_ = (DV == 128 && d0 > 0) ? *(const ALAS bf16x8*)(qst + (d0 - 1) * 1024) : qf[d0]; \
+            p = __builtin_amdgcn_mfma_f32_32x32x16_bf16(k0_, qv_, p, 0, 0, 0); } } while (0)
+#define PP_PVQK(tv, hv, tk, hq) do { \
+        const ALAS unsigned char* vb_ = lds + L_V + ((tv) & 1) * VBUF + vtr_lane_off<DV>(lane); \
+        const ALAS unsigned char* kb_ = lds + L_K + ((tk) & 1) * KBUF + (32 * (hq) + l32) * KROW + hi * 16; \
+        bf16x8 vf_[DV / 32][2], kf_[4], qv_[4]; \
+        _Pragma("unroll") for (int db = 0; db < DV / 32; ++db) { vf_[db][0] = vfrag<DV>(vb_, 2 * (hv), db); vf_[db][1] = vfrag<DV>(vb_, 2 * (hv) + 1, db); } \
+        _Pragma("unroll") for (int d0 = 0; d0 < 4; ++d0) { kf_[d0] = *(const ALAS bf16x8*)(kb_ + d0 * 32); qv_[d0] = (DV == 128 && d0 > 0) ? *(const ALAS bf16x8*)(qst + (d0 - 1) * 1024) : qf[d0]; } \
+        const bf16x8 pa_ = __builtin_bit_cast(bf16x8, pw0), pb_ = __builtin_bit_cast(bf16x8, pw1); \
+        _Pragma("unroll") for (int db = 0; db < DV / 32; ++db) o[db] = __builtin_amdgcn_mfma_f32_32x32x16_bf16(vf_[db][0], pa_, o[db], 0, 0, 0); \
+        const float mbase_ = (st_m == NEG) ? 0.f : st_m; const float ini_ = (PP_MASKED(tk) ? 0.f : cbias) - mbase_; \
+        _Pragma("unroll") for (int r = 0; r < 16; ++r) p[r] = ini_; \
+        _Pragma("unroll") for (int db = 0; db < DV / 32; ++db) o[db] = __builtin_amdgcn_mfma_f32_32x32x16_bf16(vf_[db][1], pb_, o[db], 0, 0, 0); \
+        _Pragma("unroll") for (int d0 = 0; d0 < 4; ++d0) p = __builtin_amdgcn_mfma_f32_32x32x16_bf16(kf_[d0], qv_[d0], p, 0, 0, 0); } while (0)
+#define PP_SM(ti, hk) do { \
+        if (PP_MASKED(ti)) { const int lim_ = t - (kt0 + (ti)) * 64 - 4 * hi - 32 * (hk); \
+            _Pragma("unroll") for (int g8 = 0; g8 < 16; g8 += 8) { float bv_[8]; \
+                _Pragma("unroll") for (int r = 0; r < 8; ++r) { const int d0 = lim_ - CR(g8 + r); bv_[r] = btab[min(max(d0, 0), 127)]; } \
+                _Pragma("unroll") for (int r = 0; r < 8; ++r) asm volatile("" : "+v"(bv_[r])); \
+                _Pragma("unroll") for (int r = 0; r < 8; ++r) { const int d0 = lim_ - CR(g8 + r); const bool v0 = (MODE == 2) ? ((unsigned)d0 < 128u) : (d0 >= 0); p[g8 + r] = v0 ? p[g8 + r] + bv_[r] : NEG; } } } \
+        const bool fresh_ = (st_m == NEG); const float mb_ = fresh_ ? 0.f : st_m; \
+        float mt_ = fmaxf(p[0], p[1]); \
+        _Pragma("unroll") for (int r = 2; r < 16; ++r) mt_ = fmaxf(mt_, p[r]); \
+        mt_ = pair_max(mt_); \
+        const bool need_ = fresh_ ? (mt_ > NEG) : (mt_ > 0.f); \
+        if (__any(need_)) { const float dl_ = need_ ? mt_ : 0.f, f_ = fresh_ ? 1.0f : ex2(-dl_); \
+            st_l *= f_; st_m = need_ ? mb_ + dl_ : st_m; \
+            _Pragma("unroll") for (int r = 0; r < 16; ++r) p[r] -= dl_; \
+            _Pragma("unroll") for (int db = 0; db < DV / 32; ++db) _Pragma("unroll") for (int r = 0; r < 16; ++r) o[db][r] *= f_; } \
+        float sm_ = 0.f; \
+        _Pragma("unroll") for (int r = 0; r < 16; ++r) { p[r] = ex2(p[r]); sm_ += p[r]; } \
+        st_l += sm_; \
+        pw0.x = cvtpk(p[0], p[1]); pw0.y = cvtpk(p[2], p[3]); pw0.z = cvtpk(p[4], p[5]); pw0.w = cvtpk(p[6], p[7]); \
+        pw1.x = cvtpk(p[8], p[9]); pw1.y = cvtpk(p[10], p[11]); pw1.z = cvtpk(p[12], p[13]); pw1.w = cvtpk(p[14], p[15]); } while (0)
+#define PP_STAGE(u) do { const int u_ = (u); if (u_ >= 2 && u_ < nt) tile_store<DV>(pf, lds + L_K + (u_ & 1) * KBUF, lds + L_V + (u_ & 1) * VBUF, tid); \
+        tile_load<DV>(pf, Kp, Vp, pitch, kt0 + min(max(u_ + 1, 2), nt - 1), tid); } while (0)
+#define PP_BAR() asm volatile("s_waitcnt lgkmcnt(0)\n\ts_barrier" ::: "memory")
+    if (grp == 0) {
+        PP_QK(0, 0); PP_BAR();
+        for (int ti = 0; ti < nt; ++ti) {
+            PP_SM(ti, 0); PP_BAR();
+            PP_PVQK(ti, 0, ti, 1); PP_STAGE(ti + 1); PP_BAR();
+            PP_SM(ti, 1); PP_BAR();
+            PP_PVQK(ti, 1, ti + 1, 0); PP_BAR();
+        }
+        PP_BAR();
+    } else {
+        PP_BAR();
+        PP_QK(0, 0); PP_BAR();
+        for (int ti = 0; ti < nt; ++ti) {
+            PP_SM(ti, 0); PP_STAGE(ti + 1); PP_BAR();
+            PP_PVQK(ti, 0, ti, 1); PP_BAR();
+            PP_SM(ti, 1); PP_BAR();
+            PP_PVQK(ti, 1, ti + 1, 0); PP_BAR();
+        }
+    }
+#undef PP_MASKED
+#undef PP_QK
+#undef PP_PVQK
+#undef PP_SM
+#undef PP_STAGE
+#undef PP_BAR
+}
 template <int DV> __device__ __forceinline__ void store_ot(const f32x16 (&o)[DV / 32], bf16_t* orow, int hi) {
 #pragma unroll
     for (int db = 0; db < DV / 32; ++db)
@@ -400,6 +518,12 @@
             *(u32x2*)(orow + 32 * db + 8 * rg + 4 * hi) = w; }
 }
 }
+#ifndef REP_OUT
+#define REP_OUT 1
+#endif
+#ifndef REP_DOWN
+#define REP_DOWN 1
+#endif
 #ifndef REP_INPROJ
 #define REP_INPROJ 1
 #endif
@@ -443,7 +567,8 @@
 constexpr size_t WS_WINE = 8 * MiB, WS_WOUTE = 17 * MiB, WS_WINO = 21 * MiB, WS_WOUTO = 33 * MiB, WS_WUP = 37 * MiB, WS_WDN = 81 * MiB;
 constexpr size_t WS_XB = 104 * MiB, WS_R = 232 * MiB;
 constexpr size_t WS_PROJ = WS_R, WS_AO = WS_R + 384 * MiB, WS_U = WS_R, WS_G = WS_R + 352 * MiB;
-constexpr int LDS_BYTES = 147456, LDS_MISC = 139264;
+constexpr int LDS_MISC = 150528, LDS_BYTES = 151552;
+static_assert(att::L_QS + 8 * 3072 <= LDS_MISC, "LDS map");
 constexpr int HALF_ROWS = MTOK / 2;
 
 struct Args {
@@ -618,7 +743,7 @@
             float lam, one_m_li;
             { const float li = (layer == 0) ? 0.2f : 0.47071301839f;
               const float s1 = wave_sum(a.lam_q1[e * 64 + lane] * a.lam_k1[e * 64 + lane]), s2 = wave_sum(a.lam_q2[e * 64 + lane] * a.lam_k2[e * 64 + lane]);
-              lam = __expf(s1) - __expf(s2) + li; lam = __builtin_bit_cast(float, __builtin_amdgcn_readfirstlane(__builtin_bit_cast(int, lam))); one_m_li = 1.0f - li; }
+              lam = __expf(s1) - __expf(s2) + li; lam = __builtin_bit_cast(float, __builtin_amdgcn_readfirstlane(__builtin_bit_cast(int, lam))); one_m_li = __builtin_bit_cast(float, __builtin_amdgcn_readfirstlane(__builtin_bit_cast(int, 1.0f - li))); }
             LAS float* btab = (LAS float*)(lds + att::L_BT);
 
 #if PH_DIFF
@@ -626,18 +751,18 @@
             for (int uidx = bx; uidx < 1024; uidx += G) {
                 const int j = uidx >> 8, c = uidx & 255, bh = c >> 2, s = c & 3, b = bh >> 2, h = bh & 3;
                 const int qb = (j == 0) ? s : (j == 1) ? 7 - s : (j == 2) ? 8 + s : 15 - s;
-                if (tid < 128) btab[tid] = a.rel_bias[T5B[tid] * 12 + 8 + h] * att::LOG2E;
+                { int tb = threadIdx.x; asm volatile("" : "+v"(tb)); if (tb < 128) btab[tb] = a.rel_bias[T5B[tb] * 12 + 8 + h] * att::LOG2E; }
                 const bf16* base = proj + (size_t)b * SEQ * EVEN_IN;
                 const int q0 = qb * 256, nt = 4 * qb + 4, t = q0 + 32 * wave + l32;
-                att::f32x16 o2[4]; float m2, l2; LAS unsigned* o1s = (LAS unsigned*)(lds + 57344 + wave * 8192) + lane;
+                att::f32x16 o2[4]; float m2, l2; LAS unsigned* o1s = (LAS unsigned*)(lds + att::L_O1 + wave * 8192) + lane;
                 { float m1, l1;
-                  att::attn_core<1, 128>(base + 768 + h * 128, base + 1280 + h * 128, base + 1792 + h * 128, EVEN_IN, q0, 0, nt, 1, lds, o2, m1, l1);
+                  att::attn_core_pp<1, 128>(base + 768 + h * 128, base + 1280 + h * 128, base + 1792 + h * 128, EVEN_IN, q0, 0, nt, lds, o2, m1, l1);
                   const float inv = __builtin_amdgcn_rcpf(l1 + __shfl_xor(l1, 32));
 #pragma unroll
                   for (int db = 0; db < 4; ++db)
 #pragma unroll
                       for (int k = 0; k < 8; ++k) o1s[(db * 8 + k) * 64] = att::cvtpk(o2[db][2 * k] * inv, o2[db][2 * k + 1] * inv); }
-                att::attn_core<1, 128>(base + 768 + h * 128 + 64, base + 1280 + h * 128 + 64, base + 1792 + h * 128, EVEN_IN, q0, 0, nt, 1, lds, o2, m2, l2);
+                att::attn_core_pp<1, 128>(base + 768 + h * 128 + 64, base + 1280 + h * 128 + 64, base + 1792 + h * 128, EVEN_IN, q0, 0, nt, lds, o2, m2, l2);
                 { const float inv = lam * __builtin_amdgcn_rcpf(l2 + __shfl_xor(l2, 32)); float ss = 0.f;
 #pragma unroll
                   for (int db = 0; db < 4; ++db)
@@ -653,19 +778,20 @@
                       for (int rg = 0; rg < 4; ++rg) { const f32x4 gv = *(const f32x4*)(gn + 32 * db + 8 * rg + 4 * hi);
 #pragma unroll
                           for (int k = 0; k < 4; ++k) o2[db][4 * rg + k] *= rs * gv[k]; } }
-                att::store_ot<128>(o2, ao + ((size_t)b * SEQ + t) * DM + 512 + h * 128, hi);
+                { int tb = threadIdx.x; asm volatile("" : "+v"(tb)); const int t2 = q0 + 32 * (tb >> 6) + (tb & 31);
+                  att::store_ot<128>(o2, ao + ((size_t)b * SEQ + t2) * DM + 512 + h * 128, (tb >> 5) & 1); }
             }
 #endif
 #if PH_SWA
             for (int rep_ = 0; rep_ < REP_SWA; ++rep_)
             for (int uidx = bx; uidx < 2048; uidx += G) {
                 const int qb = uidx & 15, qh = (uidx >> 4) & 7, b = uidx >> 7, kvh = qh >> 2;
-                if (tid < 128) btab[tid] = a.rel_bias[T5B[tid] * 12 + qh] * att::LOG2E;
+                { int tb = threadIdx.x; asm volatile("" : "+v"(tb)); if (tb < 128) btab[tb] = a.rel_bias[T5B[tb] * 12 + qh] * att::LOG2E; }
                 const bf16* base = proj + (size_t)b * SEQ * EVEN_IN;
                 const int q0 = qb * 256, t = q0 + 32 * wave + l32;
                 const int kt0 = (qb * 4 - 2 > 0) ? qb * 4 - 2 : 0, nt = qb * 4 + 4 - kt0;
                 att::f32x16 o[2]; float m, l;
-                att::attn_core<2, 64>(base + qh * 64, base + 512 + kvh * 64, base + 640 + kvh * 64, EVEN_IN, q0, kt0, nt, 1, lds, o, m, l);
+                att::attn_core_pp<2, 64>(base + qh * 64, base + 512 + kvh * 64, base + 640 + kvh * 64, EVEN_IN, q0, kt0, nt, lds, o, m, l);
                 const float sk = a.sinks[e * 8 + qh] * att::LOG2E;
                 const float inv = __builtin_amdgcn_rcpf(l + __shfl_xor(l, 32) + __builtin_amdgcn_exp2f(sk - m));
 #pragma unroll
@@ -693,6 +819,10 @@
         {
             const bf16* wt = even ? (const bf16*)(ws + WS_WOUTE) + (size_t)e * DM * DM : (const bf16*)(ws + WS_WOUTO) + (size_t)e * DM * DM;
             pg8::Gemm g{ao, wt, MTOK, DM, DM}; pg8::StaticOrder S; S.init(MTOK, DM, G, bx);
+#if REP_OUT > 1
+            { pg8::EpiResid Ed{xold, (float*)(ws + WS_PROJ), (bf16*)(ws + WS_PROJ + 256 * MiB), (float*)(ws + 800 * MiB)};
+              pg8::gemm_phase<pg8::EpiResid, pg8::StaticOrder, true, true>(lds, g, S, Ed); }
+#endif
             pg8::EpiResid E{xold, a.out, xb, ssq};
             pg8::gemm_phase<pg8::EpiResid, pg8::StaticOrder, true, true>(lds, g, S, E);
         }
@@ -760,6 +890,10 @@
             xcd_barrier(xbar);
             {
                 pg8::Gemm g{gbuf, wdn, HALF_ROWS, DM, DFF}; pg8::StaticOrder S; S.init(HALF_ROWS, DM, G, bx);
+#if REP_DOWN > 1
+                { pg8::EpiResid Ed{a.out + r0 * DM, (float*)(ws + 760 * MiB), (bf16*)(ws + 888 * MiB), (float*)(ws + 960 * MiB)};
+                  pg8::gemm_phase<pg8::EpiResid, pg8::StaticOrder, true, true>(lds, g, S, Ed); }
+#endif
                 pg8::EpiResid E{a.out + r0 * DM, a.out + r0 * DM, xb + r0 * DM, ssq + r0 * 16};
                 pg8::gemm_phase<pg8::EpiResid, pg8::StaticOrder, true, true>(lds, g, S, E);
             }
```

New measurement: 11.07 ms. 1.04x faster.
